# Kernel tuning notes

Measured on AMD Instinct MI355X. Metric: run time of the kernel, lower is better.

## Reference

```python
"""Hybrid diffusion / flow-matching backbone: DEPTH post-norm (DeepNorm) layers over latent tokens, with an
un-noised context prefix that passes through the same layer weights.

Inputs:  x (BATCH, SEQ, D_MODEL) noisy latent tokens on a GRID_W-wide grid (row = t // GRID_W, col = t % GRID_W);
         c (BATCH, D_MODEL) conditioning vector; ctx (BATCH, CTX_LEN, D_MODEL) context tokens;
         c_ctx (D_MODEL,) learned constant modulation vector for context tokens; per-layer weights stacked on a
         leading DEPTH axis.
Output:  latent stream (BATCH, SEQ, D_MODEL).
Each layer: adaLN-modulated parallel token mixers (chunked spatial-gating MLP, short gated conv, differential
attention with 2-D axial rotary, per-group 2-D Fourier mixing) merged by per-channel sigmoid gates and one output
projection; then an expert-choice SwiGLU mixture of experts. Residual: x <- LN(alpha * x + gate * sublayer).
"""
import math
import jax, jax.numpy as jnp
from jax import lax

D_MODEL = 1024
BATCH = 8
SEQ = 2048
DEPTH = 4

GRID_W = 64
CTX_LEN = 256
N_BRANCH = 4
CHUNK = 128
A_GROUPS = 4
A_GDIM = 64
A_WIDTH = A_GROUPS * A_GDIM
B_WIDTH = 256
CONV_W = 3
C_HEADS = 4
C_HDIM = 64
C_VDIM = 2 * C_HDIM
C_WIDTH = C_HEADS * C_VDIM
D_GROUPS = 4
D_GDIM = 64
D_WIDTH = D_GROUPS * D_GDIM
A_COLS = 2 * A_WIDTH
B_COLS = 3 * B_WIDTH
QK_COLS = C_HEADS * 2 * C_HDIM
V_COLS = C_HEADS * C_VDIM
IN_COLS = A_COLS + B_COLS + 2 * QK_COLS + V_COLS + D_WIDTH
SPLIT_AT = (A_COLS, A_COLS + B_COLS, A_COLS + B_COLS + QK_COLS, A_COLS + B_COLS + 2 * QK_COLS, A_COLS + B_COLS + 2 * QK_COLS + V_COLS)
N_EXPERTS = 16
CAP_FACTOR = 2
EXPERT_HIDDEN = 1024
Q_BLOCK = 128
ROPE_BASE = 10000.0
DN_ALPHA = (2 * DEPTH) ** 0.25
DN_BETA = (8 * DEPTH) ** -0.25
LN_EPS = 1e-5
RMS_EPS = 1e-5


def layer_norm(x, g=None, b=None):
    xf = x.astype(jnp.float32)
    mu = jnp.mean(xf, axis=-1, keepdims=True)
    var = jnp.mean(jnp.square(xf - mu), axis=-1, keepdims=True)
    y = (xf - mu) * lax.rsqrt(var + LN_EPS)
    if g is not None:
        y = y * g.astype(jnp.float32) + b.astype(jnp.float32)
    return y.astype(x.dtype)


def adaln_params(cond, w, b):
    m = jax.nn.silu(cond) @ w + b
    return jnp.split(m[..., None, :], 6, axis=-1)


def modulate(x, shift, scale):
    return layer_norm(x) * (1 + scale) + shift


def axial_rope_tables(n):
    rows = n // GRID_W
    t = jnp.arange(rows * GRID_W)
    row = (t // GRID_W).astype(jnp.float32)
    col = (t % GRID_W).astype(jnp.float32)
    half = C_HDIM // 2
    inv = ROPE_BASE ** (-jnp.arange(0, half, 2, dtype=jnp.float32) / half)
    ang = jnp.concatenate([row[:, None] * inv, col[:, None] * inv], axis=-1)
    return jnp.cos(ang), jnp.sin(ang)


def apply_rope(t, cos, sin):
    bsz, n, h, i, d = t.shape
    tp = t.astype(jnp.float32).reshape(bsz, n, h, i, d // 2, 2)
    cs = cos[None, :, None, None, :]
    sn = sin[None, :, None, None, :]
    x1, x2 = tp[..., 0], tp[..., 1]
    out = jnp.stack([x1 * cs - x2 * sn, x1 * sn + x2 * cs], axis=-1)
    return out.reshape(t.shape).astype(t.dtype)


def split_proj(z):
    za, zb, q, k, v, zd = jnp.split(z, SPLIT_AT, axis=-1)
    bsz, n = z.shape[:2]
    q = q.reshape(bsz, n, C_HEADS, 2, C_HDIM)
    k = k.reshape(bsz, n, C_HEADS, 2, C_HDIM)
    v = v.reshape(bsz, n, C_HEADS, C_VDIM)
    return za, zb, q, k, v, zd


def chunk_sgu(za, ln_g, ln_b, w_sp, b_sp):
    z = jax.nn.gelu(za)
    u, v = jnp.split(z, 2, axis=-1)
    v = layer_norm(v, ln_g, ln_b)
    bsz, n, _ = v.shape
    v = v.reshape(bsz, n // CHUNK, CHUNK, A_GROUPS, A_GDIM)
    mix = jnp.einsum('gpq,bcqgd->bcpgd', w_sp, v) + b_sp.T[:, :, None]
    return u * mix.reshape(bsz, n, A_WIDTH)


def short_conv_gate(zb, conv_w):
    gb, gc, xv = jnp.split(zb, 3, axis=-1)
    y = gc * xv
    yp = jnp.pad(y, ((0, 0), (1, 1), (0, 0)))
    conv = yp[:, :-2] * conv_w[0] + yp[:, 1:-1] * conv_w[1] + yp[:, 2:] * conv_w[2]
    return gb * conv


def fourier_mix(zd):
    bsz, n, _ = zd.shape
    zg = zd.astype(jnp.float32).reshape(bsz, n, D_GROUPS, D_GDIM)
    f = jnp.fft.fft2(zg, axes=(1, 3), norm='ortho')
    return jnp.real(f).astype(zd.dtype).reshape(bsz, n, D_WIDTH)


def diff_attention(q, k, v, lam):
    s = jnp.einsum('bqhid,bkhid->bhiqk', q.astype(jnp.float32), k.astype(jnp.float32)) * (C_HDIM ** -0.5)
    p = jax.nn.softmax(s, axis=-1)
    a = p[:, :, 0] - lam * p[:, :, 1]
    return jnp.einsum('bhqk,bkhe->bqhe', a, v.astype(jnp.float32)).astype(v.dtype)


def blocked_diff_attention(q, k, v, lam):
    bsz, n = q.shape[:2]
    nb = n // Q_BLOCK
    qb = jnp.moveaxis(q.reshape(bsz, nb, Q_BLOCK, C_HEADS, 2, C_HDIM), 1, 0)
    out = lax.map(lambda qq: diff_attention(qq, k, v, lam), qb)
    return jnp.moveaxis(out, 0, 1).reshape(bsz, n, C_HEADS, C_VDIM)


def diff_post(o, subln_g, lam_init):
    bsz, n = o.shape[:2]
    of = o.astype(jnp.float32)
    of = of * lax.rsqrt(jnp.mean(of * of, axis=-1, keepdims=True) + RMS_EPS) * subln_g.astype(jnp.float32) * (1.0 - lam_init)
    return of.astype(o.dtype).reshape(bsz, n, C_WIDTH)


def merged_mixers(h, za, zb, yc, zd, sgu_ln_g, sgu_ln_b, w_sp, b_sp, conv_w, w_gate, b_gate, w_pa, w_pb, w_pc, w_pd, w_o):
    ya = chunk_sgu(za, sgu_ln_g, sgu_ln_b, w_sp, b_sp)
    yb = short_conv_gate(zb, conv_w)
    yd = fourier_mix(zd)
    g = jax.nn.sigmoid(h @ w_gate + b_gate)
    ga, gb, gc, gd = jnp.split(g, N_BRANCH, axis=-1)
    m = ga * (ya @ w_pa) + gb * (yb @ w_pb) + gc * (yc @ w_pc) + gd * (yd @ w_pd)
    return m @ w_o


def expert_choice_moe(h, w_router, w_g, w_u, w_d):
    bsz, n, _ = h.shape
    cap = (CAP_FACTOR * n) // N_EXPERTS
    aff = jax.nn.softmax((h @ w_router).astype(jnp.float32), axis=-1)
    gate, idx = lax.top_k(jnp.swapaxes(aff, 1, 2), cap)
    bidx = jnp.arange(bsz)[:, None, None]
    xe = h[bidx, idx]
    hid = jax.nn.silu(jnp.einsum('becd,edf->becf', xe, w_g)) * jnp.einsum('becd,edf->becf', xe, w_u)
    ye = jnp.einsum('becf,efd->becd', hid, w_d) * gate[..., None].astype(h.dtype)
    return jnp.zeros_like(h).at[bidx, idx].add(ye)


def setup_inputs(seed: int = 0) -> dict:
    key = jax.random.key(seed)
    ks = iter(jax.random.split(key, 40))
    L, D, E, F = DEPTH, D_MODEL, N_EXPERTS, EXPERT_HIDDEN

    def nrm(shape, scale):
        return jax.random.normal(next(ks), shape, jnp.float32) * scale

    return {
        'x': nrm((BATCH, SEQ, D), 1.0),
        'c': nrm((BATCH, D), 1.0),
        'ctx': nrm((BATCH, CTX_LEN, D), 1.0),
        'c_ctx': nrm((D,), 1.0),
        'w_ada': nrm((L, D, 6 * D), 0.5 * D ** -0.5),
        'b_ada': nrm((L, 6 * D), 0.01),
        'w_in': nrm((L, D, IN_COLS), D ** -0.5),
        'w_gate': nrm((L, D, N_BRANCH * D), D ** -0.5),
        'b_gate': nrm((L, N_BRANCH * D), 0.01),
        'sgu_ln_g': 1.0 + nrm((L, A_WIDTH), 0.01),
        'sgu_ln_b': nrm((L, A_WIDTH), 0.01),
        'w_sp': nrm((L, A_GROUPS, CHUNK, CHUNK), CHUNK ** -0.5),
        'b_sp': 1.0 + nrm((L, A_GROUPS, CHUNK), 0.01),
        'conv_w': nrm((L, CONV_W, B_WIDTH), CONV_W ** -0.5),
        'lam_q1': nrm((L, C_HDIM), 0.1),
        'lam_k1': nrm((L, C_HDIM), 0.1),
        'lam_q2': nrm((L, C_HDIM), 0.1),
        'lam_k2': nrm((L, C_HDIM), 0.1),
        'subln_g': 1.0 + nrm((L, C_VDIM), 0.01),
        'w_pa': nrm((L, A_WIDTH, D), A_WIDTH ** -0.5),
        'w_pb': nrm((L, B_WIDTH, D), B_WIDTH ** -0.5),
        'w_pc': nrm((L, C_WIDTH, D), C_WIDTH ** -0.5),
        'w_pd': nrm((L, D_WIDTH, D), D_WIDTH ** -0.5),
        'w_o': nrm((L, D, D), DN_BETA * D ** -0.5),
        'ln1_g': 1.0 + nrm((L, D), 0.01),
        'ln1_b': nrm((L, D), 0.01),
        'w_router': nrm((L, D, E), D ** -0.5),
        'w_exp_gate': nrm((L, E, D, F), D ** -0.5),
        'w_exp_up': nrm((L, E, D, F), D ** -0.5),
        'w_exp_down': nrm((L, E, F, D), DN_BETA * F ** -0.5),
        'ln2_g': 1.0 + nrm((L, D), 0.01),
        'ln2_b': nrm((L, D), 0.01),
    }


def reference(x, c, ctx, c_ctx, w_ada, b_ada, w_in, w_gate, b_gate, sgu_ln_g, sgu_ln_b, w_sp, b_sp, conv_w, lam_q1, lam_k1, lam_q2, lam_k2, subln_g, w_pa, w_pb, w_pc, w_pd, w_o, ln1_g, ln1_b, w_router, w_exp_gate, w_exp_up, w_exp_down, ln2_g, ln2_b):
    xl, xc = x, ctx
    n = x.shape[1]
    cos, sin = axial_rope_tables(n)
    for l in range(DEPTH):
        last = l == DEPTH - 1
        lam_init = 0.8 - 0.6 * math.exp(-0.3 * l)
        lam = (jnp.exp(jnp.sum(lam_q1[l].astype(jnp.float32) * lam_k1[l].astype(jnp.float32)))
               - jnp.exp(jnp.sum(lam_q2[l].astype(jnp.float32) * lam_k2[l].astype(jnp.float32))) + lam_init)
        ada_l = adaln_params(c, w_ada[l], b_ada[l])
        ada_c = adaln_params(c_ctx, w_ada[l], b_ada[l])
        mix_w = (sgu_ln_g[l], sgu_ln_b[l], w_sp[l], b_sp[l], conv_w[l], w_gate[l], b_gate[l],
                 w_pa[l], w_pb[l], w_pc[l], w_pd[l], w_o[l])
        moe_w = (w_router[l], w_exp_gate[l], w_exp_up[l], w_exp_down[l])

        hl = modulate(xl, ada_l[0], ada_l[1])
        hc = modulate(xc, ada_c[0], ada_c[1])
        za, zb, q, k, v, zd = split_proj(hl @ w_in[l])
        zca, zcb, qc, kc, vc, zcd = split_proj(hc @ w_in[l])
        q = apply_rope(q, cos, sin)
        k = apply_rope(k, cos, sin)
        k_all = jnp.concatenate([kc, k], axis=1)
        v_all = jnp.concatenate([vc, v], axis=1)
        yc_l = diff_post(blocked_diff_attention(q, k_all, v_all, lam), subln_g[l], lam_init)
        mix_l = merged_mixers(hl, za, zb, yc_l, zd, *mix_w)
        xl = layer_norm(DN_ALPHA * xl + ada_l[2] * mix_l, ln1_g[l], ln1_b[l])

        if not last:
            yc_c = diff_post(diff_attention(qc, kc, vc, lam), subln_g[l], lam_init)
            mix_c = merged_mixers(hc, zca, zcb, yc_c, zcd, *mix_w)
            xc = layer_norm(DN_ALPHA * xc + ada_c[2] * mix_c, ln1_g[l], ln1_b[l])
            hc2 = modulate(xc, ada_c[3], ada_c[4])
            xc = layer_norm(DN_ALPHA * xc + ada_c[5] * expert_choice_moe(hc2, *moe_w), ln2_g[l], ln2_b[l])

        hl2 = modulate(xl, ada_l[3], ada_l[4])
        xl = layer_norm(DN_ALPHA * xl + ada_l[5] * expert_choice_moe(hl2, *moe_w), ln2_g[l], ln2_b[l])
    return xl
```

## Files before the change

### kernel.hip

```cpp
#include <hip/hip_runtime.h>
#include <cstdio>
#include <cstdint>

#ifndef MK_N_LAUNCHES
#define MK_N_LAUNCHES 1
#endif
#ifndef GEMM_FAST
#define GEMM_FAST 0
#endif

#define GAS __attribute__((address_space(1)))
#define LAS __attribute__((address_space(3)))
typedef unsigned short bf16;
typedef short bf16x8 __attribute__((ext_vector_type(8)));
typedef short s16x4 __attribute__((ext_vector_type(4)));
typedef float f32x4 __attribute__((ext_vector_type(4)));
typedef float f32x2 __attribute__((ext_vector_type(2)));
typedef float f32x16 __attribute__((ext_vector_type(16)));
typedef unsigned u32x4 __attribute__((ext_vector_type(4)));
typedef unsigned u32x2 __attribute__((ext_vector_type(2)));

constexpr int D = 1024, NB = 8, SEQ = 2048, CTXL = 256, NL = 4;
constexpr int RL = NB * SEQ, RC = NB * CTXL, R = RL + RC;
constexpr int ZC = 3328, YC = 1280, PC = 4096, M2C = 2048;
constexpr int NE = 16, CAPL = 256, CAPC = 32;
constexpr int HROWS = NE * NB * CAPL + NE * NB * CAPC;
constexpr float LN_EPS = 1e-5f, RMS_EPS = 1e-5f, DN_ALPHA = 1.6817928305074290f;

constexpr size_t MiB = 1u << 20;
constexpr size_t WS_CTL = 0, CTL_ZERO_BYTES = 1 * MiB;
constexpr size_t WS_ADA = 1 * MiB;
constexpr size_t WS_LAM = 2 * MiB;
constexpr size_t WS_WSPB = 2 * MiB + 4096;
constexpr size_t WS_ROPE = 3 * MiB;
constexpr size_t WS_FCTX = 4 * MiB;
constexpr size_t WS_AFF = 5 * MiB;
constexpr size_t WS_IDX = 7 * MiB;
constexpr size_t WS_GV = 7 * MiB + 512 * 1024;
constexpr size_t WS_INV = 8 * MiB;
constexpr size_t WS_FLAT = 10 * MiB;
constexpr size_t WS_ZT = 26 * MiB;
constexpr size_t WS_X = 44 * MiB;
constexpr size_t WS_HL = 116 * MiB;
constexpr size_t WS_Y = 152 * MiB;
constexpr size_t WS_R1 = 197 * MiB;
constexpr size_t WS_R2 = 314 * MiB;
constexpr size_t WS_W = 458 * MiB;
constexpr size_t WL_IN = 0, WL_G = 7 * MiB, WL_P = 15 * MiB, WL_O = 19 * MiB, WL_GU = 23 * MiB, WL_D = 87 * MiB, WL_STRIDE = 119 * MiB;
constexpr size_t WS_END = WS_W + 4 * WL_STRIDE;
constexpr int CW_BAR = 4096;

__device__ __forceinline__ unsigned cvt_pk_bf16(float lo, float hi) { unsigned r; asm volatile("v_cvt_pk_bf16_f32 %0, %1, %2" : "=v"(r) : "v"(lo), "v"(hi)); return r; }
__device__ __forceinline__ float bf2f(unsigned short b) { return __uint_as_float((unsigned)b << 16); }
__device__ __forceinline__ float bflo(unsigned w) { return __uint_as_float(w << 16); }
__device__ __forceinline__ float bfhi(unsigned w) { return __uint_as_float(w & 0xffff0000u); }
__device__ __forceinline__ unsigned short f2bf(float f) { return (unsigned short)(cvt_pk_bf16(f, 0.f) & 0xffffu); }
__device__ __forceinline__ float wave_sum(float v) {
#pragma unroll
    for (int o = 1; o < 64; o <<= 1) v += __shfl_xor(v, o);
    return v;
}
__device__ __forceinline__ int wave_sum_i(int v) {
#pragma unroll
    for (int o = 1; o < 64; o <<= 1) v += __shfl_xor(v, o);
    return v;
}
__device__ __forceinline__ float sigmoid_f(float x) { return __builtin_amdgcn_rcpf(1.f + __expf(-x)); }
__device__ __forceinline__ float gelu_tanh(float x) { const float y = 0.7978845608028654f * (x + 0.044715f * x * x * x); return x * sigmoid_f(2.f * y); }
#define LDS_WAIT() asm volatile("s_waitcnt lgkmcnt(0)" ::: "memory")
#define VM_WAIT() asm volatile("s_waitcnt vmcnt(0)" ::: "memory")

__device__ __forceinline__ int tid_opaque(int wv) { unsigned z = 0u; asm volatile("" : "+v"(z)); return wv * 64 + (int)__builtin_amdgcn_mbcnt_hi(~0u, __builtin_amdgcn_mbcnt_lo(~0u, z)); }
#define XB_TMO      128
#define XB_XCNT(j)  (256  + 64 * (j))
#define XB_XSUB(j)  (1280 + 64 * (j))
#define XB_XGEN(j)  (2304 + 64 * (j))
#define XB_TOP      3328
#define XB_TOPGEN   3392
#define XCD_BAR_WORDS 3456
#define XB_SPIN_CAP (1u << 22)
__device__ __forceinline__ unsigned xb_ld(unsigned* p)              { return __hip_atomic_load(p, __ATOMIC_RELAXED, __HIP_MEMORY_SCOPE_AGENT); }
__device__ __forceinline__ unsigned xb_add(unsigned* p, unsigned v) { return __hip_atomic_fetch_add(p, v, __ATOMIC_RELAXED, __HIP_MEMORY_SCOPE_AGENT); }
__device__ __forceinline__ unsigned xb_xcc_id() { return (unsigned)__builtin_amdgcn_s_getreg((3 << 11) | 20) & 0xFu; }
#define XB_SPIN(cond, bar) do { unsigned _sp = 0; while (cond) { __builtin_amdgcn_s_sleep(1); \
    if ((++_sp & 255u) == 0u) { if (xb_ld(&(bar)[XB_TMO])) break; if (_sp > XB_SPIN_CAP) { atomicAdd(&(bar)[XB_TMO], 1u); break; } } } } while (0)
struct XcdBarrier { unsigned* bar; unsigned x; volatile LAS unsigned* st; };
__device__ __forceinline__ XcdBarrier xcd_barrier_post(unsigned* bar, volatile LAS unsigned* st) {
    XcdBarrier b; b.bar = bar; b.x = xb_xcc_id(); b.st = st;
    if (threadIdx.x == 0) (void)xb_add(&bar[XB_XCNT(b.x)], 1u);
    return b;
}
__device__ __forceinline__ void xcd_barrier_complete(unsigned* bar, unsigned x, unsigned& nloc, unsigned& nx) {
    const unsigned G = gridDim.x * gridDim.y * gridDim.z;
    unsigned sum, cnt, mine, sp = 0u;
    for (;;) {
        sum = 0u; cnt = 0u; mine = 0u;
#pragma unroll
        for (unsigned j = 0; j < 16; ++j) { const unsigned c = xb_ld(&bar[XB_XCNT(j)]); sum += c; cnt += (c > 0u) ? 1u : 0u; mine = (j == x) ? c : mine; }
        if (sum == G) break;
        __builtin_amdgcn_s_sleep(1);
        if ((++sp & 255u) == 0u) { if (xb_ld(&bar[XB_TMO])) break; if (sp > XB_SPIN_CAP) { atomicAdd(&bar[XB_TMO], 1u); break; } }
    }
    nloc = mine > 0u ? mine : 1u; nx = cnt > 0u ? cnt : 1u;
}
__device__ __forceinline__ void xcd_barrier(const XcdBarrier& b, int wv) {
    asm volatile("s_waitcnt vmcnt(0)" ::: "memory");
    __syncthreads();
    if (tid_opaque(wv) == 0) {
        unsigned* bar = b.bar;
        __builtin_amdgcn_s_waitcnt(0);
        unsigned nloc = b.st[0], nx = b.st[1];
        if (nloc == 0u) { xcd_barrier_complete(bar, b.x, nloc, nx); b.st[0] = nloc; b.st[1] = nx; }
        const unsigned old = xb_add(&bar[XB_XSUB(b.x)], 1u);
        const unsigned gen = old / nloc;
        if (old + 1u == (gen + 1u) * nloc) {
            __builtin_amdgcn_fence(__ATOMIC_RELEASE, "agent");
            asm volatile("s_waitcnt vmcnt(0)" ::: "memory");
            const unsigned og = xb_add(&bar[XB_TOP], 1u);
            const unsigned tg = og / nx;
            if (og + 1u == (tg + 1u) * nx) xb_add(&bar[XB_TOPGEN], 1u);
            else XB_SPIN(xb_ld(&bar[XB_TOPGEN]) == tg, bar);
            __builtin_amdgcn_fence(__ATOMIC_ACQUIRE, "agent");
            xb_add(&bar[XB_XGEN(b.x)], 1u);
            asm volatile("s_waitcnt vmcnt(0)" ::: "memory");
        } else {
            XB_SPIN(xb_ld(&bar[XB_XGEN(b.x)]) == gen, bar);
            __builtin_amdgcn_fence(__ATOMIC_ACQUIRE, "agent");
            asm volatile("s_waitcnt vmcnt(0)" ::: "memory");
        }
    }
    __syncthreads();
}

struct Args { const float* in[32]; float* out; unsigned char* ws; int ph_lo, ph_hi; };
enum { I_X = 0, I_C, I_CTX, I_CCTX, I_WADA, I_BADA, I_WIN, I_WGATE, I_BGATE, I_SGUG, I_SGUB, I_WSP, I_BSP, I_CONVW, I_LQ1, I_LK1, I_LQ2, I_LK2, I_SUBLN,
       I_WPA, I_WPB, I_WPC, I_WPD, I_WO, I_LN1G, I_LN1B, I_WROUTER, I_WEG, I_WEU, I_WED, I_LN2G, I_LN2B };

__device__ __forceinline__ const Args& fresh_args() { auto p = (const __attribute__((address_space(4))) Args*)__builtin_amdgcn_kernarg_segment_ptr(); asm volatile("" : "+s"(p)); return *(const Args*)p; }
struct Unit { const bf16* A; const bf16* B; const int* gidx; int lda, ldb, K, pm, pn, aux; };
__device__ __forceinline__ int perm32(int rho) { const int n = rho >> 4, i = rho & 15; return 8 * (i >> 2) + 4 * n + (i & 3); }

template <class Epi, class Sched>
__device__ __forceinline__ void gemm_phase_simple(LAS unsigned char* lds, const Sched& S, const Epi& E, int wv) {
    const int tid = tid_opaque(wv), wid = __builtin_amdgcn_readfirstlane(tid >> 6), lane = tid & 63, wr = wid >> 2, wc = wid & 3, fr = lane & 15, fq = lane >> 4;
    Unit u;
    for (int i = 0; S.next(i, u); ++i) {
        f32x4 acc[2][2][4][2];
#pragma unroll
        for (int a = 0; a < 2; ++a)
#pragma unroll
            for (int b = 0; b < 2; ++b)
#pragma unroll
                for (int m = 0; m < 4; ++m)
#pragma unroll
                    for (int n = 0; n < 2; ++n) acc[a][b][m][n] = (f32x4){0.f, 0.f, 0.f, 0.f};
        unsigned ao[2][4], bo[2][2];
#pragma unroll
        for (int ai = 0; ai < 2; ++ai)
#pragma unroll
            for (int m = 0; m < 4; ++m) { const int r = ai * 128 + wr * 64 + m * 16 + fr; const unsigned gr = u.gidx ? (unsigned)u.gidx[r] : (unsigned)r; ao[ai][m] = gr * (unsigned)u.lda + fq * 8; }
#pragma unroll
        for (int bj = 0; bj < 2; ++bj)
#pragma unroll
            for (int n = 0; n < 2; ++n) { const int slot = n * 16 + fr; const int rr = Epi::PERM ? perm32(slot) : slot; bo[bj][n] = (unsigned)(bj * 128 + wc * 32 + rr) * (unsigned)u.ldb + fq * 8; }
        for (int k0 = 0; k0 < u.K; k0 += 64) {
#pragma unroll
            for (int ai = 0; ai < 2; ++ai) {
                bf16x8 At[4][2];
#pragma unroll
                for (int m = 0; m < 4; ++m)
#pragma unroll
                    for (int k = 0; k < 2; ++k) At[m][k] = *(const bf16x8*)(u.A + k0 + k * 32 + ao[ai][m]);
#pragma unroll
                for (int bj = 0; bj < 2; ++bj) {
                    bf16x8 Bf[2][2];
#pragma unroll
                    for (int n = 0; n < 2; ++n)
#pragma unroll
                        for (int k = 0; k < 2; ++k) Bf[n][k] = *(const bf16x8*)(u.B + k0 + k * 32 + bo[bj][n]);
#pragma unroll
                    for (int m = 0; m < 4; ++m)
#pragma unroll
                        for (int n = 0; n < 2; ++n)
#pragma unroll
                            for (int k = 0; k < 2; ++k) acc[ai][bj][m][n] = __builtin_amdgcn_mfma_f32_16x16x32_bf16(Bf[n][k], At[m][k], acc[ai][bj][m][n], 0, 0, 0);
                }
            }
        }
        E(acc, u, wr, wc, fr, fq);
    }
}


constexpr int HTB = 128 * 64 * 2, GATHER_OFF = 131072 + 1024;
__device__ __forceinline__ int lds_byte(int r, int c) { const int st = (r >> 4) * 2 + (c >> 5), rr = r & 15, cc = c & 31, ob = rr * 64 + cc * 2; return st * 1024 + (ob ^ (((ob >> 9) & 1) << 5)); }
__device__ __forceinline__ void stage_rc(int b, int& Rr, int& Cc) { const int st = b / 1024, sb = b % 1024, swz = sb ^ (((sb >> 9) & 1) << 5); Rr = (st >> 1) * 16 + swz / 64; Cc = (st & 1) * 32 + (swz % 64) / 2; }
template <class Epi, class Sched>
__device__ __forceinline__ void gemm_phase(LAS unsigned char* lds, const Sched& S, const Epi& E, int wv) {
    const int tid = tid_opaque(wv), wid = __builtin_amdgcn_readfirstlane(tid >> 6), lane = tid & 63, wr = wid >> 2, wc = wid & 3, fr = lane & 15, fq = lane >> 4;
    Unit cur, nxt; int ui = 0;
    if (!S.next(0, cur)) return;
    if (Sched::GATHER) {
        LAS int* gl = (LAS int*)(lds + GATHER_OFF);
        Unit t_;
        for (int i = 0; S.next(i, t_); ++i) if (tid < 256) gl[i * 256 + tid] = t_.gidx[tid];
        __syncthreads();
    }
    int sR[2], sC[2], sRb[2];
#pragma unroll
    for (int i = 0; i < 2; ++i) { int Rr, Cc; stage_rc(tid * 16 + i * 8192, Rr, Cc); sR[i] = Rr; sC[i] = Cc; sRb[i] = Epi::PERM ? ((Rr & ~31) + perm32(Rr & 31)) : Rr; }
    const unsigned ldsw = (unsigned)wid * 1024u;
    const int aoff = lds_byte(wr * 64 + fr, fq * 8), boff = lds_byte(wc * 32 + fr, fq * 8);
    unsigned vA[2][2], vB[2]; size_t hB;
#define G_OFFS(u_, ui_) do { _Pragma("unroll") for (int h_ = 0; h_ < 2; ++h_) _Pragma("unroll") for (int i_ = 0; i_ < 2; ++i_) { const int r_ = h_ * 128 + sR[i_]; \
        const unsigned gr_ = Sched::GATHER ? (unsigned)((LAS int*)(lds + GATHER_OFF))[(ui_) * 256 + r_] : (unsigned)r_; vA[h_][i_] = (gr_ * (unsigned)(u_).lda + (unsigned)sC[i_]) * 2u; } \
        _Pragma("unroll") for (int i_ = 0; i_ < 2; ++i_) vB[i_] = ((unsigned)sRb[i_] * (unsigned)(u_).ldb + (unsigned)sC[i_]) * 2u; hB = (size_t)(u_).ldb * 256; } while (0)
#define G_SA(b, h) (((b) * 2 + (h)) * HTB)
#define G_SB(b, h) ((4 + (b) * 2 + (h)) * HTB)
#define G_STAGE(bufoff, gbase, voff) do { _Pragma("unroll") for (int _i = 0; _i < 2; ++_i) \
        __builtin_amdgcn_global_load_lds((const unsigned*)((const char*)(gbase) + (voff)[_i]), (LAS unsigned*)(lds + (bufoff) + ldsw + _i * 8192), 16, 0, 0); } while (0)
#define G_LDA(dst, b, h) do { _Pragma("unroll") for (int m = 0; m < 4; ++m) _Pragma("unroll") for (int k = 0; k < 2; ++k) dst[m][k] = *(const LAS bf16x8*)(lds + G_SA(b, h) + aoff + m * 2048 + k * 1024); } while (0)
#define G_LDB(dst, b, h) do { _Pragma("unroll") for (int n = 0; n < 2; ++n) _Pragma("unroll") for (int k = 0; k < 2; ++k) dst[n][k] = *(const LAS bf16x8*)(lds + G_SB(b, h) + boff + n * 2048 + k * 1024); } while (0)
#define G_MMA(ai, bj, At_, Bt_) do { __builtin_amdgcn_s_setprio(1); _Pragma("unroll") for (int m = 0; m < 4; ++m) _Pragma("unroll") for (int n = 0; n < 2; ++n) _Pragma("unroll") for (int k = 0; k < 2; ++k) \
        acc[ai][bj][m][n] = __builtin_amdgcn_mfma_f32_16x16x32_bf16(Bt_[n][k], At_[m][k], acc[ai][bj][m][n], 0, 0, 0); __builtin_amdgcn_s_setprio(0); } while (0)
#define G_WAIT_V(n) asm volatile("s_waitcnt vmcnt(" #n ")" ::: "memory")
#define G_WAIT_L(n) asm volatile("s_waitcnt lgkmcnt(" #n ")" ::: "memory")
#define G_BAR __builtin_amdgcn_s_barrier()
#define G_SCHED __builtin_amdgcn_sched_barrier(0)
    f32x4 acc[2][2][4][2];
#pragma unroll
    for (int a = 0; a < 2; ++a)
#pragma unroll
        for (int b = 0; b < 2; ++b)
#pragma unroll
            for (int m = 0; m < 4; ++m)
#pragma unroll
                for (int n = 0; n < 2; ++n) acc[a][b][m][n] = (f32x4){0.f, 0.f, 0.f, 0.f};
    bf16x8 At[4][2], B0[2][2], B1[2][2];
    const char* cA = (const char*)cur.A; const char* cB = (const char*)cur.B;
    const size_t kstep = 128;
    G_OFFS(cur, 0);
    G_STAGE(G_SB(0, 0), cB, vB); G_STAGE(G_SB(0, 1), cB + hB, vB); G_STAGE(G_SA(0, 0), cA, vA[0]); G_STAGE(G_SA(0, 1), cA, vA[1]);
    if (wr == 1) G_BAR;
    G_WAIT_V(2); G_BAR;
    G_STAGE(G_SB(1, 0), cB + kstep, vB); G_STAGE(G_SA(1, 0), cA + kstep, vA[0]); G_STAGE(G_SB(1, 1), cB + hB + kstep, vB);
    G_WAIT_V(6); G_BAR;
    for (;;) {
        const bool has_next = S.next(ui + 1, nxt);
        const char* nA = has_next ? (const char*)nxt.A : cA; const char* nB = has_next ? (const char*)nxt.B : cB;
        const int nt = cur.K >> 6;
        for (int t = 0; t < nt; t += 2) {
            const bool last = (t == nt - 2);
            const char* a1 = cA + (size_t)(t + 1) * kstep;
            const char* a2 = last ? nA : cA + (size_t)(t + 2) * kstep; const char* b2 = last ? nB : cB + (size_t)(t + 2) * kstep;
            const char* a3 = a2 + kstep; const char* b3 = b2 + kstep;
            G_LDB(B0, 0, 0); G_LDB(B1, 0, 1); G_SCHED; G_LDA(At, 0, 0); G_STAGE(G_SA(1, 1), a1, vA[1]);
            if (last && has_next) G_OFFS(nxt, ui + 1);
            G_WAIT_V(8); G_WAIT_L(0); G_BAR; G_MMA(0, 0, At, B0); G_MMA(0, 1, At, B1); G_BAR; G_SCHED;
            G_LDA(At, 0, 1); G_STAGE(G_SB(0, 0), b2, vB); G_STAGE(G_SB(0, 1), b2 + hB, vB); G_STAGE(G_SA(0, 0), a2, vA[0]);
            G_WAIT_V(8); G_WAIT_L(0); G_BAR; G_MMA(1, 0, At, B0); G_MMA(1, 1, At, B1); G_BAR; G_SCHED;
            G_LDB(B0, 1, 0); G_LDB(B1, 1, 1); G_SCHED; G_LDA(At, 1, 0); G_STAGE(G_SA(0, 1), a2, vA[1]);
            G_WAIT_V(8); G_WAIT_L(0); G_BAR; G_MMA(0, 0, At, B0); G_MMA(0, 1, At, B1); G_BAR; G_SCHED;
            G_LDA(At, 1, 1); G_STAGE(G_SB(1, 0), b3, vB); G_STAGE(G_SB(1, 1), b3 + hB, vB); G_STAGE(G_SA(1, 0), a3, vA[0]);
            G_WAIT_V(8); G_WAIT_L(0); G_BAR; G_MMA(1, 0, At, B0); G_MMA(1, 1, At, B1); G_BAR; G_SCHED;
        }
        if (wr == 0) G_BAR;
        E(acc, cur, wr, wc, fr, fq);
        if (!has_next) break;
#pragma unroll
        for (int a = 0; a < 2; ++a)
#pragma unroll
            for (int b = 0; b < 2; ++b)
#pragma unroll
                for (int m = 0; m < 4; ++m)
#pragma unroll
                    for (int n = 0; n < 2; ++n) acc[a][b][m][n] = (f32x4){0.f, 0.f, 0.f, 0.f};
        cur = nxt; cA = nA; cB = nB; ++ui;
        if (wr == 1) G_BAR;
    }
    G_WAIT_V(0);
    G_BAR;
#undef G_OFFS
#undef G_SA
#undef G_SB
#undef G_STAGE
#undef G_LDA
#undef G_LDB
#undef G_MMA
#undef G_WAIT_V
#undef G_WAIT_L
#undef G_BAR
#undef G_SCHED
}

#define EPI_ROWS_BEGIN _Pragma("unroll") for (int ai = 0; ai < 2; ++ai) _Pragma("unroll") for (int m = 0; m < 4; ++m) { const int rl = ai * 128 + wr * 64 + m * 16 + fr;
#define EPI_ROWS_END }
__device__ __forceinline__ u32x4 pack8(const f32x4 a, const f32x4 b) { u32x4 w; w.x = cvt_pk_bf16(a[0], a[1]); w.y = cvt_pk_bf16(a[2], a[3]); w.z = cvt_pk_bf16(b[0], b[1]); w.w = cvt_pk_bf16(b[2], b[3]); return w; }
__device__ __forceinline__ void unpack8(const u32x4 w, float (&f)[8]) { f[0] = bflo(w.x); f[1] = bfhi(w.x); f[2] = bflo(w.y); f[3] = bfhi(w.y); f[4] = bflo(w.z); f[5] = bfhi(w.z); f[6] = bflo(w.w); f[7] = bfhi(w.w); }

struct EpiIn {
    static constexpr bool PERM = true;
    bf16* Z; bf16* ZT; const float* ropec; const float* ropes;
    __device__ __forceinline__ void operator()(const f32x4 (&acc)[2][2][4][2], const Unit& u, int wr, int wc, int fr, int fq) const {
        const int pn = u.pn; const bool lat = u.pm < 64;
        EPI_ROWS_BEGIN
            const int row = u.pm * 256 + rl;
#pragma unroll
            for (int bj = 0; bj < 2; ++bj) {
                const int col0 = pn * 256 + bj * 128 + wc * 32 + 8 * fq;
                f32x4 v0 = acc[ai][bj][m][0], v1 = acc[ai][bj][m][1];
                if (pn < 2) {
#pragma unroll
                    for (int j = 0; j < 4; ++j) { v0[j] = gelu_tanh(v0[j]); v1[j] = gelu_tanh(v1[j]); }
                } else if (pn >= 5 && pn <= 8 && lat) {
                    const int t = row & 2047, p0 = (col0 & 63) >> 1;
                    const f32x4 cs = *(const f32x4*)(ropec + t * 32 + p0), sn = *(const f32x4*)(ropes + t * 32 + p0);
                    const f32x4 a = v0, b = v1;
                    v0[0] = a[0] * cs[0] - a[1] * sn[0]; v0[1] = a[0] * sn[0] + a[1] * cs[0];
                    v0[2] = a[2] * cs[1] - a[3] * sn[1]; v0[3] = a[2] * sn[1] + a[3] * cs[1];
                    v1[0] = b[0] * cs[2] - b[1] * sn[2]; v1[1] = b[0] * sn[2] + b[1] * cs[2];
                    v1[2] = b[2] * cs[3] - b[3] * sn[3]; v1[3] = b[2] * sn[3] + b[3] * cs[3];
                }
                if (pn < 11) {
                    *(u32x4*)(Z + (size_t)row * ZC + col0) = pack8(v0, v1);
                } else {
                    const int cc = col0 - pn * 256;
#pragma unroll
                    for (int j = 0; j < 8; ++j) {
                        const float val = j < 4 ? v0[j & 3] : v1[j & 3];
                        size_t o;
                        if (lat) { const int b = row >> 11, n = row & 2047; o = ((size_t)(b * 256 + cc + j)) * 4096 + (pn == 12 ? 2048 : 0) + n; }
                        else { const int rc = row - RL, b = rc >> 8, n = rc & 255; o = (size_t)8 * 256 * 4096 + ((size_t)(b * 256 + cc + j)) * 512 + (pn == 12 ? 256 : 0) + n; }
                        ZT[o] = f2bf(val);
                    }
                }
            }
        EPI_ROWS_END
    }
};
struct EpiStoreBf16 {
    static constexpr bool PERM = true;
    bf16* O; int ldc;
    __device__ __forceinline__ void operator()(const f32x4 (&acc)[2][2][4][2], const Unit& u, int wr, int wc, int fr, int fq) const {
        EPI_ROWS_BEGIN
#pragma unroll
            for (int bj = 0; bj < 2; ++bj) { const int col0 = u.pn * 256 + bj * 128 + wc * 32 + 8 * fq;
                *(u32x4*)(O + (size_t)(u.aux + rl) * ldc + col0) = pack8(acc[ai][bj][m][0], acc[ai][bj][m][1]); }
        EPI_ROWS_END
    }
};
struct EpiGate {
    static constexpr bool PERM = true;
    const bf16* P; bf16* M2; const float* bgate;
    __device__ __forceinline__ void operator()(const f32x4 (&acc)[2][2][4][2], const Unit& u, int wr, int wc, int fr, int fq) const {
        const int p = u.pn >> 3, cb = (u.pn & 7) * 128 + wc * 32 + 8 * fq;
        float b0[8], b1[8];
        { const f32x4 x0 = *(const f32x4*)(bgate + (2 * p) * 1024 + cb), x1 = *(const f32x4*)(bgate + (2 * p) * 1024 + cb + 4), y0 = *(const f32x4*)(bgate + (2 * p + 1) * 1024 + cb), y1 = *(const f32x4*)(bgate + (2 * p + 1) * 1024 + cb + 4);
#pragma unroll
          for (int j = 0; j < 4; ++j) { b0[j] = x0[j]; b0[4 + j] = x1[j]; b1[j] = y0[j]; b1[4 + j] = y1[j]; } }
        EPI_ROWS_BEGIN
            const size_t row = (size_t)u.pm * 256 + rl;
            float p0[8], p1[8];
            unpack8(*(const u32x4*)(P + row * PC + (2 * p) * 1024 + cb), p0);
            unpack8(*(const u32x4*)(P + row * PC + (2 * p + 1) * 1024 + cb), p1);
            f32x4 o0, o1;
#pragma unroll
            for (int j = 0; j < 4; ++j) {
                o0[j] = sigmoid_f(acc[ai][0][m][0][j] + b0[j]) * p0[j] + sigmoid_f(acc[ai][1][m][0][j] + b1[j]) * p1[j];
                o1[j] = sigmoid_f(acc[ai][0][m][1][j] + b0[4 + j]) * p0[4 + j] + sigmoid_f(acc[ai][1][m][1][j] + b1[4 + j]) * p1[4 + j];
            }
            *(u32x4*)(M2 + row * M2C + p * 1024 + cb) = pack8(o0, o1);
        EPI_ROWS_END
    }
};
struct EpiF32 {
    static constexpr bool PERM = false;
    float* C; int ldc;
    __device__ __forceinline__ void operator()(const f32x4 (&acc)[2][2][4][2], const Unit& u, int wr, int wc, int fr, int fq) const {
        EPI_ROWS_BEGIN
            float* rowp = C + ((size_t)u.pm * 256 + rl) * ldc + u.pn * 256 + wc * 32 + 4 * fq;
#pragma unroll
            for (int bj = 0; bj < 2; ++bj)
#pragma unroll
                for (int n = 0; n < 2; ++n) *(f32x4*)(rowp + bj * 128 + n * 16) = acc[ai][bj][m][n];
        EPI_ROWS_END
    }
};
struct EpiSwiglu {
    static constexpr bool PERM = true;
    bf16* HID;
    __device__ __forceinline__ void operator()(const f32x4 (&acc)[2][2][4][2], const Unit& u, int wr, int wc, int fr, int fq) const {
        EPI_ROWS_BEGIN
            f32x4 o0, o1;
#pragma unroll
            for (int j = 0; j < 4; ++j) { const float g0 = acc[ai][0][m][0][j], g1 = acc[ai][0][m][1][j];
                o0[j] = g0 * sigmoid_f(g0) * acc[ai][1][m][0][j]; o1[j] = g1 * sigmoid_f(g1) * acc[ai][1][m][1][j]; }
            *(u32x4*)(HID + ((size_t)u.pm * 256 + rl) * 1024 + u.pn * 128 + wc * 32 + 8 * fq) = pack8(o0, o1);
        EPI_ROWS_END
    }
};
struct EpiDown {
    static constexpr bool PERM = true;
    bf16* YE; const float* GV;
    __device__ __forceinline__ void operator()(const f32x4 (&acc)[2][2][4][2], const Unit& u, int wr, int wc, int fr, int fq) const {
        EPI_ROWS_BEGIN
            const size_t row = (size_t)u.pm * 256 + rl; const float g = GV[row];
#pragma unroll
            for (int bj = 0; bj < 2; ++bj) *(u32x4*)(YE + row * 1024 + u.pn * 256 + bj * 128 + wc * 32 + 8 * fq) = pack8(acc[ai][bj][m][0] * g, acc[ai][bj][m][1] * g);
        EPI_ROWS_END
    }
};

struct SchedIn {
    static constexpr bool GATHER = false;
    const bf16* HL; const bf16* W; int G, c; bool last;
    __device__ __forceinline__ bool next(int i, Unit& u) const {
        const int idx = i * G + c; int pm, pn;
        if (!last) { if (idx >= 72 * 13) return false; pm = idx / 13; pn = idx % 13; }
        else { if (idx >= 64 * 13 + 32) return false; if (idx < 64 * 13) { pm = idx / 13; pn = idx % 13; } else { const int q = idx - 64 * 13; pm = 64 + (q >> 2); pn = 7 + (q & 3); } }
        u.A = HL + (size_t)pm * 256 * D; u.B = W + (size_t)pn * 256 * D; u.gidx = nullptr; u.lda = D; u.ldb = D; u.K = D; u.pm = pm; u.pn = pn; u.aux = 0; return true;
    }
};
struct SchedFourier {
    static constexpr bool GATHER = false;
    const bf16* FL; const bf16* FC; const bf16* ZT; int G, c; bool last;
    __device__ __forceinline__ bool next(int i, Unit& u) const {
        const int idx = i * G + c; if (idx >= (last ? 64 : 72)) return false;
        u.gidx = nullptr; u.pn = 4;
        if (idx < 64) { const int b = idx >> 3, pm = idx & 7; u.A = FL + (size_t)pm * 256 * 4096; u.B = ZT + (size_t)b * 256 * 4096; u.lda = 4096; u.ldb = 4096; u.K = 4096; u.pm = idx; u.aux = b * 2048 + pm * 256; }
        else { const int b = idx - 64; u.A = FC; u.B = ZT + (size_t)8 * 256 * 4096 + (size_t)b * 256 * 512; u.lda = 512; u.ldb = 512; u.K = 512; u.pm = idx; u.aux = RL + b * 256; }
        return true;
    }
};
struct SchedP {
    static constexpr bool GATHER = false;
    const bf16* Y; const bf16* W; int G, c, npan;
    __device__ __forceinline__ bool next(int i, Unit& u) const {
        const int idx = i * G + c; if (idx >= npan * 16) return false;
        const int pm = idx >> 4, q = idx & 15, br = q >> 2, pnl = q & 3;
        const int coff = br == 0 ? 0 : (br == 1 ? 256 : (br == 2 ? 512 : 1024));
        u.A = Y + (size_t)pm * 256 * YC + coff; u.B = W + ((size_t)br * 1024 + pnl * 256) * 512; u.gidx = nullptr; u.lda = YC; u.ldb = 512; u.K = br == 2 ? 512 : 256; u.pm = pm; u.pn = q; u.aux = pm * 256; return true;
    }
};
struct SchedGate {
    static constexpr bool GATHER = false;
    const bf16* HL; const bf16* W; int G, c, npan;
    __device__ __forceinline__ bool next(int i, Unit& u) const {
        const int idx = i * G + c; if (idx >= npan * 16) return false;
        const int pm = idx >> 4, tn = idx & 15;
        u.A = HL + (size_t)pm * 256 * D; u.B = W + (size_t)tn * 256 * D; u.gidx = nullptr; u.lda = D; u.ldb = D; u.K = D; u.pm = pm; u.pn = tn; u.aux = 0; return true;
    }
};
struct SchedWo {
    static constexpr bool GATHER = false;
    const bf16* M2; const bf16* W; int G, c, npan;
    __device__ __forceinline__ bool next(int i, Unit& u) const {
        const int idx = i * G + c; if (idx >= npan * 4) return false;
        const int pm = idx >> 2, pn = idx & 3;
        u.A = M2 + (size_t)pm * 256 * M2C; u.B = W + (size_t)pn * 256 * M2C; u.gidx = nullptr; u.lda = M2C; u.ldb = M2C; u.K = M2C; u.pm = pm; u.pn = pn; u.aux = 0; return true;
    }
};
struct SchedE1 {
    static constexpr bool GATHER = true;
    const bf16* HL; const bf16* W; const int* IDX; int G, c, npanel;
    __device__ __forceinline__ bool next(int i, Unit& u) const {
        const int idx = i * G + c; if (idx >= npanel * 8) return false;
        const int panel = idx >> 3, tn = idx & 7, e = panel < 128 ? (panel >> 3) : (panel - 128);
        u.A = HL; u.B = W + ((size_t)e * 2048 + tn * 256) * D; u.gidx = IDX + panel * 256; u.lda = D; u.ldb = D; u.K = D; u.pm = panel; u.pn = tn; u.aux = e; return true;
    }
};
struct SchedE2 {
    static constexpr bool GATHER = false;
    const bf16* HID; const bf16* W; int G, c, npanel;
    __device__ __forceinline__ bool next(int i, Unit& u) const {
        const int idx = i * G + c; if (idx >= npanel * 4) return false;
        const int panel = idx >> 2, pn = idx & 3, e = panel < 128 ? (panel >> 3) : (panel - 128);
        u.A = HID + (size_t)panel * 256 * 1024; u.B = W + ((size_t)e * 1024 + pn * 256) * 1024; u.gidx = nullptr; u.lda = 1024; u.ldb = 1024; u.K = 1024; u.pm = panel; u.pn = pn; u.aux = e; return true;
    }
};

constexpr int AT_SHM_V = 64 * 128 * 2, AT_SHM_K = 64 * 64 * 2;
#define KSWZ64(row, colB) ((row) * 128 + ((colB) ^ ((((row) >> 1) & 7) << 4)))
#define SBAR() __builtin_amdgcn_sched_barrier(0)
__device__ __forceinline__ int crow(int r, int hi) { return (r & 3) + 8 * (r >> 2) + 4 * hi; }
constexpr float AT_SCALE = 0.125f, AT_THR = 8.f;
__device__ __forceinline__ void partialSM(f32x16& p0, f32x16& p1, float& m_reg, float& mn, float& alpha) {
    constexpr float C = AT_SCALE * 1.4426950408889634f;
    float pmax = p0[0];
#pragma unroll
    for (int r = 1; r < 16; ++r) pmax = fmaxf(pmax, p0[r]);
#pragma unroll
    for (int r = 0; r < 16; ++r) pmax = fmaxf(pmax, p1[r]);
    { auto rr = __builtin_amdgcn_permlane32_swap(__float_as_uint(pmax), __float_as_uint(pmax), false, false);
      pmax = fmaxf(__uint_as_float(rr[0]), __uint_as_float(rr[1])); }
    if (__builtin_expect(__all(pmax - m_reg <= AT_THR / AT_SCALE), 1)) { mn = m_reg; alpha = 1.f; }
    else { mn = fmaxf(m_reg, pmax); alpha = __builtin_amdgcn_exp2f((m_reg - mn) * C); m_reg = mn; }
    const float mnC = -mn * C;
#pragma unroll
    for (int r = 0; r < 16; ++r) p0[r] = fmaf(p0[r], C, mnC);
#pragma unroll
    for (int r = 0; r < 16; ++r) p1[r] = fmaf(p1[r], C, mnC);
#pragma unroll
    for (int r = 0; r < 16; ++r) p0[r] = __builtin_amdgcn_exp2f(p0[r]);
}
__device__ __forceinline__ void finishSM(f32x16& p0, f32x16& p1, float alpha, float& l_reg, bf16x8& pa0, bf16x8& pa1, bf16x8& pa2, bf16x8& pa3) {
#pragma unroll
    for (int r = 0; r < 16; ++r) p1[r] = __builtin_amdgcn_exp2f(p1[r]);
    float ps = 0;
#pragma unroll
    for (int r = 0; r < 16; ++r) ps += p0[r];
#pragma unroll
    for (int r = 0; r < 16; ++r) ps += p1[r];
    { auto rr = __builtin_amdgcn_permlane32_swap(__float_as_uint(ps), __float_as_uint(ps), false, false);
      ps = __uint_as_float(rr[0]) + __uint_as_float(rr[1]); }
    l_reg = l_reg * alpha + ps;
#define PK4(P, BASE, OUT) do { unsigned a0 = cvt_pk_bf16(P[BASE + 0], P[BASE + 1]), a1 = cvt_pk_bf16(P[BASE + 2], P[BASE + 3]);   \
    unsigned b0 = cvt_pk_bf16(P[BASE + 4], P[BASE + 5]), b1 = cvt_pk_bf16(P[BASE + 6], P[BASE + 7]);                              \
    auto r0 = __builtin_amdgcn_permlane32_swap(a0, b0, false, false); auto r1 = __builtin_amdgcn_permlane32_swap(a1, b1, false, false); \
    u32x4 w = {r0[0], r1[0], r0[1], r1[1]}; OUT = *reinterpret_cast<bf16x8*>(&w); } while (0)
    PK4(p0, 0, pa0); PK4(p0, 8, pa1); PK4(p1, 0, pa2); PK4(p1, 8, pa3);
#undef PK4
}
__device__ __forceinline__ void qkt(f32x16& p0, f32x16& p1, const LAS char* Ks, const bf16x8 (&qr)[4], int r32, int hi) {
    p0 = f32x16{}; p1 = f32x16{};
#pragma unroll
    for (int d0 = 0; d0 < 4; ++d0) { const int cb = (d0 * 16 + hi * 8) * 2;
        const bf16x8 b0 = *(const LAS bf16x8*)(Ks + KSWZ64(r32, cb));
        const bf16x8 b1 = *(const LAS bf16x8*)(Ks + KSWZ64(32 + r32, cb));
        p0 = __builtin_amdgcn_mfma_f32_32x32x16_bf16(b0, qr[d0], p0, 0, 0, 0);
        p1 = __builtin_amdgcn_mfma_f32_32x32x16_bf16(b1, qr[d0], p1, 0, 0, 0); }
}
__device__ __forceinline__ int v_st(int k, int c) { const int kk = (k & ~0xC) | ((k & 4) << 1) | ((k & 8) >> 1); return ((kk >> 3) * 4 + (c >> 5)) * 512 + ((kk & 7) * 32 + (c & 31)) * 2; }
__device__ __forceinline__ int v_rd_base(int lane) { return ((lane & 3) << 3) | (((lane >> 2) & 3) << 6) | (((lane >> 4) & 1) << 5) | (((lane >> 5) & 1) << 8); }
constexpr int v_rd_off(int d0, int ks, int half) { return d0 * 512 + ks * 4096 + half * 2048; }
template <int OFF> __device__ __forceinline__ s16x4 tr_read(int vb) {
    s16x4 r; asm volatile("ds_read_b64_tr_b16 %0, %1 offset:%2" : "=&v"(r) : "v"(vb), "i"(OFF) : "memory"); return r;
}
template <int D0> __device__ __forceinline__ void pv_one(f32x16& od, int vb, bf16x8 pa0, bf16x8 pa1, bf16x8 pa2, bf16x8 pa3) {
    const s16x4 l0 = tr_read<v_rd_off(D0, 0, 0)>(vb), h0 = tr_read<v_rd_off(D0, 0, 1)>(vb), l1 = tr_read<v_rd_off(D0, 1, 0)>(vb), h1 = tr_read<v_rd_off(D0, 1, 1)>(vb);
    const s16x4 l2 = tr_read<v_rd_off(D0, 2, 0)>(vb), h2 = tr_read<v_rd_off(D0, 2, 1)>(vb), l3 = tr_read<v_rd_off(D0, 3, 0)>(vb), h3 = tr_read<v_rd_off(D0, 3, 1)>(vb);
    asm volatile("s_waitcnt lgkmcnt(0)" ::: "memory"); SBAR();
#define PK(L, H) (bf16x8){L[0], L[1], L[2], L[3], H[0], H[1], H[2], H[3]}
    od = __builtin_amdgcn_mfma_f32_32x32x16_bf16(pa0, PK(l0, h0), od, 0, 0, 0);
    od = __builtin_amdgcn_mfma_f32_32x32x16_bf16(pa1, PK(l1, h1), od, 0, 0, 0);
    od = __builtin_amdgcn_mfma_f32_32x32x16_bf16(pa2, PK(l2, h2), od, 0, 0, 0);
    od = __builtin_amdgcn_mfma_f32_32x32x16_bf16(pa3, PK(l3, h3), od, 0, 0, 0);
#undef PK
}
__device__ __forceinline__ void pv_d0(f32x16 (&o)[4], int vb, bf16x8 pa0, bf16x8 pa1, bf16x8 pa2, bf16x8 pa3) {
    pv_one<0>(o[0], vb, pa0, pa1, pa2, pa3); pv_one<1>(o[1], vb, pa0, pa1, pa2, pa3); pv_one<2>(o[2], vb, pa0, pa1, pa2, pa3); pv_one<3>(o[3], vb, pa0, pa1, pa2, pa3);
}
template <int pass> __device__ __forceinline__ void attn_pass(const bf16* Z, float* O1, int qrow0, int crow0, int lrow0, int ntc, int nt, int h, LAS char* lds, int wv) {
    const int tid = tid_opaque(wv), wid = tid >> 6, lane = tid & 63, r32 = lane & 31, hi = lane >> 5;
    LAS char* V_lds = lds; LAS char* K_lds = lds + 2 * AT_SHM_V;
    LAS float* ws = (LAS float*)(lds + 2 * AT_SHM_V + 2 * AT_SHM_K) + wid * 64; LAS float* li_l = ws; LAS float* al_l = ws + 32;
    const int sr = tid >> 4, sc = (tid & 15) * 8, vst0 = v_st(sr, sc), vst1 = v_st(32 + sr, sc);
    const int srk = tid >> 3, sck = (tid & 7) * 8;
    const int vgo0 = sr * ZC + sc, kgo0 = srk * ZC + sck, kst0 = KSWZ64(srk, sck * 2);
    const int vb0 = (int)(uintptr_t)V_lds + v_rd_base(lane);
    {
        float m_reg = -1e30f, l_reg = 0; f32x16 o[4] = {}; bf16x8 qr[4];
        const bf16* Qw = Z + (size_t)(qrow0 + wid * 32 + r32) * ZC + 1280 + h * 128 + pass * 64 + hi * 8;
#pragma unroll
        for (int d0 = 0; d0 < 4; ++d0) qr[d0] = *(const bf16x8*)(Qw + d0 * 16);
        const bf16* Kc = Z + 1792 + h * 128 + pass * 64; const bf16* Vc = Z + 2304 + h * 128;
        struct { bf16x8 vs0, vs1, ks0; } sr_[2];
#define KROW(t) ((t) < ntc ? crow0 + (t) * 64 : lrow0 + ((t) - ntc) * 64)
#define SLOAD(i, t) do { const size_t _r = (size_t)__builtin_amdgcn_readfirstlane(KROW(t)) * ZC; const bf16* _v = Vc + _r; const bf16* _k = Kc + _r; \
    sr_[i].vs0 = *(const bf16x8*)(_v + vgo0); sr_[i].vs1 = *(const bf16x8*)(_v + vgo0 + 32 * ZC); sr_[i].ks0 = *(const bf16x8*)(_k + kgo0); } while (0)
#define SWRITE(b, i) do { *(LAS bf16x8*)(V_lds + (b) * AT_SHM_V + vst0) = sr_[i].vs0; *(LAS bf16x8*)(V_lds + (b) * AT_SHM_V + vst1) = sr_[i].vs1; \
    *(LAS bf16x8*)(K_lds + (b) * AT_SHM_K + kst0) = sr_[i].ks0; } while (0)
#define SWAIT() asm volatile("s_waitcnt vmcnt(3)" ::: "memory")
#define RESC(a) do { if (__any((a) < 1.f)) { if (hi == 0) al_l[r32] = (a); asm volatile("s_waitcnt lgkmcnt(0)" ::: "memory"); \
    _Pragma("unroll") for (int d = 0; d < 4; ++d) _Pragma("unroll") for (int r = 0; r < 16; ++r) o[d][r] *= al_l[crow(r, hi)]; } } while (0)
        f32x16 pA0, pA1, pB0, pB1; float mnA, mnB, alA, alB; bf16x8 pa0, pa1, pa2, pa3;
        __syncthreads();
        SLOAD(0, 0); asm volatile("s_waitcnt vmcnt(0)" ::: "memory"); SWRITE(0, 0); __syncthreads();
        qkt(pA0, pA1, K_lds, qr, r32, hi); partialSM(pA0, pA1, m_reg, mnA, alA);
        SLOAD(1, 1); if (2 < nt) SLOAD(0, 2);
        SWAIT(); SWRITE(1, 1); __syncthreads();
        for (int j = 1; j + 1 < nt; j += 2) {
            SBAR(); qkt(pB0, pB1, K_lds + AT_SHM_K, qr, r32, hi);
            finishSM(pA0, pA1, alA, l_reg, pa0, pa1, pa2, pa3); SBAR();
            SLOAD(1, j + 2); SBAR();
            pv_d0(o, vb0, pa0, pa1, pa2, pa3); partialSM(pB0, pB1, m_reg, mnB, alB);
            __syncthreads(); SWAIT(); SWRITE(0, 0);
            RESC(alB); __syncthreads();
            SBAR(); qkt(pA0, pA1, K_lds, qr, r32, hi);
            finishSM(pB0, pB1, alB, l_reg, pa0, pa1, pa2, pa3); SBAR();
            if (j + 3 < nt) SLOAD(0, j + 3); SBAR();
            pv_d0(o, vb0 + AT_SHM_V, pa0, pa1, pa2, pa3); partialSM(pA0, pA1, m_reg, mnA, alA);
            __syncthreads(); SWAIT(); SWRITE(1, 1);
            RESC(alA); __syncthreads();
        }
        SBAR(); qkt(pB0, pB1, K_lds + AT_SHM_K, qr, r32, hi);
        finishSM(pA0, pA1, alA, l_reg, pa0, pa1, pa2, pa3); SBAR();
        pv_d0(o, vb0, pa0, pa1, pa2, pa3); partialSM(pB0, pB1, m_reg, mnB, alB);
        __syncthreads(); RESC(alB);
        finishSM(pB0, pB1, alB, l_reg, pa0, pa1, pa2, pa3); SBAR();
        pv_d0(o, vb0 + AT_SHM_V, pa0, pa1, pa2, pa3);
        if (hi == 0) li_l[r32] = l_reg; asm volatile("s_waitcnt lgkmcnt(0)" ::: "memory");
#pragma unroll
        for (int r = 0; r < 16; ++r) { const float rl_ = __builtin_amdgcn_rcpf(li_l[crow(r, hi)]);
#pragma unroll
            for (int d0 = 0; d0 < 4; ++d0) o[d0][r] *= rl_; }
        const int orow0 = qrow0 + wid * 32;
        float* Op = O1 + (size_t)pass * ((size_t)R * 512);
#pragma unroll
        for (int r = 0; r < 16; ++r)
#pragma unroll
            for (int d0 = 0; d0 < 4; ++d0) Op[(size_t)(orow0 + crow(r, hi)) * 512 + h * 128 + d0 * 32 + r32] = o[d0][r];
    }
#undef KROW
#undef SLOAD
#undef SWRITE
#undef SWAIT
#undef RESC
}
__device__ __forceinline__ void attn_combine(float* O1, bf16* Y, int qrow0, int h, float lam, float osc, const float* subg, int wv) {
    const int tid = tid_opaque(wv), wid = tid >> 6, lane = tid & 63;
    asm volatile("s_waitcnt vmcnt(0)" ::: "memory");
    {
        const float* O2 = O1 + (size_t)R * 512; const int orow0 = qrow0 + wid * 32;
        const float g0 = subg[lane] * osc, g1 = subg[64 + lane] * osc;
        for (int rr = 0; rr < 32; ++rr) {
            const size_t o_ = (size_t)(orow0 + rr) * 512 + h * 128 + lane;
            const float a0 = __hip_atomic_load(O1 + o_, __ATOMIC_RELAXED, __HIP_MEMORY_SCOPE_AGENT), a1 = __hip_atomic_load(O1 + o_ + 64, __ATOMIC_RELAXED, __HIP_MEMORY_SCOPE_AGENT);
            const float b0 = __hip_atomic_load(O2 + o_, __ATOMIC_RELAXED, __HIP_MEMORY_SCOPE_AGENT), b1 = __hip_atomic_load(O2 + o_ + 64, __ATOMIC_RELAXED, __HIP_MEMORY_SCOPE_AGENT);
            const float v0 = a0 - lam * b0, v1 = a1 - lam * b1;
            const float ss = wave_sum(v0 * v0 + v1 * v1);
            const float rs = 1.0f / sqrtf(ss * (1.f / 128.f) + RMS_EPS);
            bf16* yr = Y + (size_t)(orow0 + rr) * YC + 512 + h * 128 + lane;
            yr[0] = f2bf(v0 * rs * g0); yr[64] = f2bf(v1 * rs * g1);
        }
    }
}

__device__ __forceinline__ float dpp_row_sum(float v) {
    v += __int_as_float(__builtin_amdgcn_update_dpp(0, __float_as_int(v), 0xB1, 0xF, 0xF, true));
    v += __int_as_float(__builtin_amdgcn_update_dpp(0, __float_as_int(v), 0x4E, 0xF, 0xF, true));
    v += __int_as_float(__builtin_amdgcn_update_dpp(0, __float_as_int(v), 0x141, 0xF, 0xF, true));
    v += __int_as_float(__builtin_amdgcn_update_dpp(0, __float_as_int(v), 0x140, 0xF, 0xF, true));
    return v;
}
__device__ __forceinline__ float dpp_row_max(float v) {
    v = fmaxf(v, __int_as_float(__builtin_amdgcn_update_dpp(0, __float_as_int(v), 0xB1, 0xF, 0xF, true)));
    v = fmaxf(v, __int_as_float(__builtin_amdgcn_update_dpp(0, __float_as_int(v), 0x4E, 0xF, 0xF, true)));
    v = fmaxf(v, __int_as_float(__builtin_amdgcn_update_dpp(0, __float_as_int(v), 0x141, 0xF, 0xF, true)));
    v = fmaxf(v, __int_as_float(__builtin_amdgcn_update_dpp(0, __float_as_int(v), 0x140, 0xF, 0xF, true)));
    return v;
}
__device__ __forceinline__ float wave_sum_fast(float v) {
    v = dpp_row_sum(v);
    const float r0 = __int_as_float(__builtin_amdgcn_readlane(__float_as_int(v), 0)), r1 = __int_as_float(__builtin_amdgcn_readlane(__float_as_int(v), 16));
    const float r2 = __int_as_float(__builtin_amdgcn_readlane(__float_as_int(v), 32)), r3 = __int_as_float(__builtin_amdgcn_readlane(__float_as_int(v), 48));
    return (r0 + r1) + (r2 + r3);
}
__device__ __forceinline__ void row_stats(const f32x4 (&v)[4], float& mean, float& rstd) {
    float s = 0.f;
#pragma unroll
    for (int j = 0; j < 4; ++j) s += (v[j][0] + v[j][1]) + (v[j][2] + v[j][3]);
    mean = wave_sum_fast(s) * (1.f / D); float q = 0.f;
#pragma unroll
    for (int j = 0; j < 4; ++j) { const f32x4 d = v[j] - mean; q += (d[0] * d[0] + d[1] * d[1]) + (d[2] * d[2] + d[3] * d[3]); }
    rstd = 1.0f / sqrtf(wave_sum_fast(q) * (1.f / D) + LN_EPS);
}
template <bool WANT>
__device__ __forceinline__ void store_h(bf16* HLrow, const f32x4 (&v)[4], float mean, float rstd, const float* shift, const float* scale, int lane, f32x4 (&hv)[4]) {
#pragma unroll
    for (int j = 0; j < 4; ++j) { const int c = 4 * lane + 256 * j; const f32x4 sh = *(const f32x4*)(shift + c), sc = *(const f32x4*)(scale + c);
        const f32x4 h = (v[j] - mean) * rstd * (sc + 1.f) + sh; u32x2 w; w.x = cvt_pk_bf16(h[0], h[1]); w.y = cvt_pk_bf16(h[2], h[3]); *(u32x2*)(HLrow + c) = w; if (WANT) hv[j] = h; }
}
template <int MODE>
__device__ __forceinline__ void ph_ln(const Args& a, int l, bool last, LAS unsigned char* lds, int G, int wg, int wv) {
    const int tid = tid_opaque(wv), lane = tid & 63, wave = tid >> 6, gw = wg * 8 + wave, NGW = G * 8;
    float* X = (float*)(a.ws + WS_X); bf16* HL = (bf16*)(a.ws + WS_HL); const float* ADA = (const float*)(a.ws + WS_ADA);
    LAS float* wr_l = (LAS float*)lds;
    if (MODE == 1) {
        const float* wrt = a.in[I_WROUTER] + (size_t)l * D * NE;
        for (int i = tid; i < D * NE; i += 512) { const int k = i >> 4, e = i & 15; wr_l[e * D + k] = wrt[i]; }
        __syncthreads();
    }
    const int nrows = (MODE != 0 && last) ? RL : R;
    for (int row0 = gw * 2; row0 < nrows; row0 += NGW * 2) {
        const int bc = row0 < RL ? (row0 >> 11) : 8;
        f32x4 v[2][4]; float mean[2], rstd[2];
        if (MODE == 0) {
#pragma unroll
            for (int rr = 0; rr < 2; ++rr) { const int row = row0 + rr; const float* src = row < RL ? a.in[I_X] + (size_t)row * D : a.in[I_CTX] + (size_t)(row - RL) * D;
#pragma unroll
                for (int j = 0; j < 4; ++j) { v[rr][j] = *(const f32x4*)(src + 4 * lane + 256 * j); *(f32x4*)(X + (size_t)row * D + 4 * lane + 256 * j) = v[rr][j]; } }
            const float* ad = ADA + (size_t)(0 * 9 + bc) * 6144; f32x4 hv[4];
#pragma unroll
            for (int rr = 0; rr < 2; ++rr) { row_stats(v[rr], mean[rr], rstd[rr]); store_h<false>(HL + (size_t)(row0 + rr) * D, v[rr], mean[rr], rstd[rr], ad, ad + 1024, lane, hv); }
        } else {
            const float* ad = ADA + (size_t)(l * 9 + bc) * 6144;
            const float* gate = ad + (MODE == 1 ? 2048 : 5120);
            if (MODE == 1) {
                f32x4 tv[2][4];
#pragma unroll
                for (int rr = 0; rr < 2; ++rr) { const float* T = (const float*)(a.ws + WS_R2) + (size_t)(row0 + rr) * D;
#pragma unroll
                    for (int j = 0; j < 4; ++j) { const int c = 4 * lane + 256 * j; v[rr][j] = *(const f32x4*)(X + (size_t)(row0 + rr) * D + c); tv[rr][j] = *(const f32x4*)(T + c); } }
#pragma unroll
                for (int j = 0; j < 4; ++j) { const f32x4 gt = *(const f32x4*)(gate + 4 * lane + 256 * j);
#pragma unroll
                    for (int rr = 0; rr < 2; ++rr) v[rr][j] = v[rr][j] * DN_ALPHA + gt * tv[rr][j]; }
            } else {
                const bf16* YE = (const bf16*)(a.ws + WS_R2 + 72 * MiB);
                f32x4 mo[2][4];
#pragma unroll
                for (int rr = 0; rr < 2; ++rr) {
#pragma unroll
                    for (int j = 0; j < 4; ++j) { v[rr][j] = *(const f32x4*)(X + (size_t)(row0 + rr) * D + 4 * lane + 256 * j); mo[rr][j] = (f32x4){0.f, 0.f, 0.f, 0.f}; } }
                const int* INV = (const int*)(a.ws + WS_INV) + (size_t)row0 * 16;
                const int myinv = lane < 32 ? INV[lane] : -1;
                unsigned long long mask = __ballot(myinv >= 0);
                while (mask) { const int src = __builtin_ctzll(mask); mask &= mask - 1; const int r = __builtin_amdgcn_readlane(myinv, src);
                    u32x2 w[4];
#pragma unroll
                    for (int j = 0; j < 4; ++j) w[j] = *(const u32x2*)(YE + (size_t)r * 1024 + 4 * lane + 256 * j);
                    if (src < 16) {
#pragma unroll
                        for (int j = 0; j < 4; ++j) { mo[0][j][0] += bflo(w[j].x); mo[0][j][1] += bfhi(w[j].x); mo[0][j][2] += bflo(w[j].y); mo[0][j][3] += bfhi(w[j].y); }
                    } else {
#pragma unroll
                        for (int j = 0; j < 4; ++j) { mo[1][j][0] += bflo(w[j].x); mo[1][j][1] += bfhi(w[j].x); mo[1][j][2] += bflo(w[j].y); mo[1][j][3] += bfhi(w[j].y); }
                    } }
#pragma unroll
                for (int j = 0; j < 4; ++j) { const f32x4 gt = *(const f32x4*)(gate + 4 * lane + 256 * j);
#pragma unroll
                    for (int rr = 0; rr < 2; ++rr) v[rr][j] = v[rr][j] * DN_ALPHA + gt * mo[rr][j]; }
            }
#pragma unroll
            for (int rr = 0; rr < 2; ++rr) row_stats(v[rr], mean[rr], rstd[rr]);
            const float* g = a.in[MODE == 1 ? I_LN1G : I_LN2G] + l * D; const float* b = a.in[MODE == 1 ? I_LN1B : I_LN2B] + l * D;
#pragma unroll
            for (int j = 0; j < 4; ++j) { const int c = 4 * lane + 256 * j; const f32x4 gg = *(const f32x4*)(g + c), bb = *(const f32x4*)(b + c);
#pragma unroll
                for (int rr = 0; rr < 2; ++rr) { v[rr][j] = (v[rr][j] - mean[rr]) * rstd[rr] * gg + bb; *(f32x4*)(X + (size_t)(row0 + rr) * D + c) = v[rr][j];
                    if (MODE == 2 && last) *(f32x4*)(a.out + (size_t)(row0 + rr) * D + c) = v[rr][j]; } }
            if (MODE == 1 || !last) {
                const float* ad2 = MODE == 1 ? ad + 3072 : ADA + (size_t)((l + 1) * 9 + bc) * 6144;
#pragma unroll
                for (int rr = 0; rr < 2; ++rr) row_stats(v[rr], mean[rr], rstd[rr]);
#pragma unroll
                for (int rr = 0; rr < 2; ++rr) {
                    f32x4 hv[4];
                    store_h<MODE == 1>(HL + (size_t)(row0 + rr) * D, v[rr], mean[rr], rstd[rr], ad2, ad2 + 1024, lane, hv);
                    if (MODE == 1) {
                        float lg[16];
#pragma unroll
                        for (int e = 0; e < 16; ++e) { float s_ = 0.f;
#pragma unroll
                            for (int j = 0; j < 4; ++j) { const f32x4 w = *(const LAS f32x4*)(wr_l + e * D + 4 * lane + 256 * j); s_ += (hv[j][0] * w[0] + hv[j][1] * w[1]) + (hv[j][2] * w[2] + hv[j][3] * w[3]); }
                            lg[e] = dpp_row_sum(s_); }
                        float m_ = 0.f;
#pragma unroll
                        for (int e = 0; e < 16; ++e) m_ = ((lane & 15) == e) ? lg[e] : m_;
                        m_ += __shfl_xor(m_, 16); m_ += __shfl_xor(m_, 32);
                        const float mx = dpp_row_max(m_), ex = expf(m_ - mx), se = dpp_row_sum(ex);
                        float* AFF = (float*)(a.ws + WS_AFF); const int row = row0 + rr;
                        if (lane < 16) {
                            if (row < RL) AFF[((size_t)(row >> 11) * 16 + lane) * 2048 + (row & 2047)] = ex / se;
                            else { const int rc = row - RL; AFF[(size_t)8 * 16 * 2048 + ((size_t)(rc >> 8) * 16 + lane) * 256 + (rc & 255)] = ex / se; }
                        }
                    }
                }
            }
        }
    }
}

__device__ __forceinline__ int block_excl_scan(int v, LAS int* wtot, int lane, int wave, int& total) {
    int inc = v;
#pragma unroll
    for (int o = 1; o < 64; o <<= 1) { const int t = __shfl_up(inc, o); if (lane >= o) inc += t; }
    if (lane == 63) wtot[wave] = inc;
    __syncthreads();
    int base = 0, tot = 0;
#pragma unroll
    for (int w = 0; w < 8; ++w) { const int x = wtot[w]; tot += x; if (w < wave) base += x; }
    __syncthreads();
    total = tot; return base + inc - v;
}
__device__ __forceinline__ void ph_topk(const Args& a, bool last, LAS unsigned char* lds, int G, int wg, int wv) {
    const int tid = tid_opaque(wv), lane = tid & 63, wave = tid >> 6;
    LAS unsigned* cnt = (LAS unsigned*)lds; LAS int* wtot = (LAS int*)(lds + 256);
    const float* AFF = (const float*)(a.ws + WS_AFF); int* IDX = (int*)(a.ws + WS_IDX); float* GV = (float*)(a.ws + WS_GV); int* INV = (int*)(a.ws + WS_INV);
    const int nunits = last ? 128 : 256;
    for (int u = wg; u < nunits; u += G) {
        const bool lat = u < 128; const int b = lat ? (u >> 4) : ((u - 128) >> 4), e = u & 15;
        const int n = lat ? 2048 : 256, cap = lat ? CAPL : CAPC;
        const float* af = lat ? AFF + ((size_t)b * 16 + e) * 2048 : AFF + (size_t)8 * 16 * 2048 + ((size_t)b * 16 + e) * 256;
        const int rowbase = lat ? b * 2048 : RL + b * 256;
        const int hid0 = lat ? (e * 8 + b) * 256 : 32768 + e * 256 + b * 32;
        unsigned key[4]; const int t0 = 4 * tid;
        if (t0 < n) { const u32x4 kv = *(const u32x4*)(af + t0); key[0] = kv.x; key[1] = kv.y; key[2] = kv.z; key[3] = kv.w; } else { key[0] = key[1] = key[2] = key[3] = 0u; }
        if (tid < 32) cnt[tid] = 0u;
        __syncthreads();
        unsigned prefix = 0u; int rem = cap;
        for (int bit = 30; bit >= 0; --bit) {
            const unsigned want = (prefix >> bit) | 1u;
            int c = 0;
#pragma unroll
            for (int j = 0; j < 4; ++j) c += ((key[j] >> bit) == want) ? 1 : 0;
            c = wave_sum_i(c);
            if (lane == 0 && c) __hip_atomic_fetch_add(&cnt[bit], (unsigned)c, __ATOMIC_RELAXED, __HIP_MEMORY_SCOPE_WORKGROUP);
            __syncthreads();
            const int tot = (int)cnt[bit];
            if (tot >= rem) prefix |= (1u << bit); else rem -= tot;
        }
        int eqc = 0;
#pragma unroll
        for (int j = 0; j < 4; ++j) eqc += (key[j] == prefix) ? 1 : 0;
        int dummy; int eqb = block_excl_scan(eqc, wtot, lane, wave, dummy);
        bool sel[4]; int selc = 0;
#pragma unroll
        for (int j = 0; j < 4; ++j) { bool s = key[j] > prefix; if (key[j] == prefix) { s = eqb < rem; ++eqb; } sel[j] = s; selc += s ? 1 : 0; }
        int slot = block_excl_scan(selc, wtot, lane, wave, dummy);
        if (t0 < n) {
#pragma unroll
            for (int j = 0; j < 4; ++j) { const int row = rowbase + t0 + j;
                if (sel[j]) { IDX[hid0 + slot] = row; GV[hid0 + slot] = __uint_as_float(key[j]); INV[(size_t)row * 16 + e] = hid0 + slot; ++slot; }
                else INV[(size_t)row * 16 + e] = -1; }
        }
        __syncthreads();
    }
}

constexpr int VT_LD = 136;
__device__ __forceinline__ void ph_prep(const Args& a, int l, bool last, LAS unsigned char* lds, int G, int wg, int wv) {
    const int tid = tid_opaque(wv), lane = tid & 63, wave = __builtin_amdgcn_readfirstlane(tid >> 6), fr = lane & 15, fq = lane >> 4;
    const bf16* Z = (const bf16*)(a.ws + WS_R1); bf16* Y = (bf16*)(a.ws + WS_Y);
    const bf16* Wb = (const bf16*)(a.ws + WS_WSPB) + (size_t)l * 4 * 128 * 128;
    LAS bf16* vT = (LAS bf16*)lds;
    const int nch = last ? 128 : 144;
    for (int ck = wg; ck < nch; ck += G) {
        const int r0 = ck * 128;
        {
            float g[4], bb[4];
#pragma unroll
            for (int i = 0; i < 4; ++i) { g[i] = a.in[I_SGUG][l * 256 + lane + 64 * i]; bb[i] = a.in[I_SGUB][l * 256 + lane + 64 * i]; }
#pragma unroll 2
            for (int i2 = 0; i2 < 8; ++i2) { const int q = wave * 16 + i2 * 2;
                float x[2][4];
#pragma unroll
                for (int rr = 0; rr < 2; ++rr)
#pragma unroll
                    for (int i = 0; i < 4; ++i) x[rr][i] = bf2f(Z[(size_t)(r0 + q + rr) * ZC + 256 + lane + 64 * i]);
#pragma unroll
                for (int rr = 0; rr < 2; ++rr) {
                    const float mean = wave_sum_fast((x[rr][0] + x[rr][1]) + (x[rr][2] + x[rr][3])) * (1.f / 256.f);
#pragma unroll
                    for (int i = 0; i < 4; ++i) x[rr][i] -= mean;
                    const float var = wave_sum_fast((x[rr][0] * x[rr][0] + x[rr][1] * x[rr][1]) + (x[rr][2] * x[rr][2] + x[rr][3] * x[rr][3])) * (1.f / 256.f);
                    const float rstd = 1.0f / sqrtf(var + LN_EPS);
#pragma unroll
                    for (int i = 0; i < 4; ++i) x[rr][i] = x[rr][i] * rstd * g[i] + bb[i];
                }
#pragma unroll
                for (int i = 0; i < 4; ++i) *(LAS unsigned*)(vT + (lane + 64 * i) * VT_LD + q) = cvt_pk_bf16(x[0][i], x[1][i]);
            }
        }
        __syncthreads();
        {
            const int g = wave & 3, ph = wave >> 2;
            f32x4 acc[4][4];
#pragma unroll
            for (int ct = 0; ct < 4; ++ct)
#pragma unroll
                for (int pt = 0; pt < 4; ++pt) acc[ct][pt] = (f32x4){0.f, 0.f, 0.f, 0.f};
            const bf16* Wg = Wb + (size_t)(g * 128 + ph * 64 + fr) * 128 + fq * 8;
            const LAS bf16* vA = vT + (g * 64 + fr) * VT_LD + fq * 8;
#pragma unroll
            for (int kk = 0; kk < 4; ++kk) {
                bf16x8 af[4], bfm[4];
#pragma unroll
                for (int ct = 0; ct < 4; ++ct) af[ct] = *(const LAS bf16x8*)(vA + ct * 16 * VT_LD + kk * 32);
#pragma unroll
                for (int pt = 0; pt < 4; ++pt) bfm[pt] = *(const bf16x8*)(Wg + pt * 16 * 128 + kk * 32);
#pragma unroll
                for (int ct = 0; ct < 4; ++ct)
#pragma unroll
                    for (int pt = 0; pt < 4; ++pt) acc[ct][pt] = __builtin_amdgcn_mfma_f32_16x16x32_bf16(af[ct], bfm[pt], acc[ct][pt], 0, 0, 0);
            }
            const float* bsp = a.in[I_BSP] + (l * 4 + g) * 128;
#pragma unroll
            for (int pt = 0; pt < 4; ++pt) { const int p = ph * 64 + pt * 16 + fr; const float bias = bsp[p]; const size_t row = (size_t)(r0 + p);
#pragma unroll
                for (int ct = 0; ct < 4; ++ct) { const int c = g * 64 + ct * 16 + 4 * fq; const u32x2 uw = *(const u32x2*)(Z + row * ZC + c);
                    u32x2 o; o.x = cvt_pk_bf16(bflo(uw.x) * (acc[ct][pt][0] + bias), bfhi(uw.x) * (acc[ct][pt][1] + bias)); o.y = cvt_pk_bf16(bflo(uw.y) * (acc[ct][pt][2] + bias), bfhi(uw.y) * (acc[ct][pt][3] + bias));
                    *(u32x2*)(Y + row * YC + c) = o; } }
        }
        {
            const int c0 = (tid & 31) * 8, rr0 = tid >> 5; const int seqlen = r0 < RL ? 2048 : 256;
            float w0[8], w1[8], w2[8];
#pragma unroll
            for (int j = 0; j < 8; ++j) { w0[j] = a.in[I_CONVW][(l * 3 + 0) * 256 + c0 + j]; w1[j] = a.in[I_CONVW][(l * 3 + 1) * 256 + c0 + j]; w2[j] = a.in[I_CONVW][(l * 3 + 2) * 256 + c0 + j]; }
            for (int ps = 0; ps < 8; ++ps) { const int row = r0 + ps * 16 + rr0; const bf16* zr = Z + (size_t)row * ZC;
                const bool hp = (row % seqlen) != 0, hn = ((row + 1) % seqlen) != 0;
                float yc[8], yp[8], yn[8], gbv[8], t0[8], t1[8];
                unpack8(*(const u32x4*)(zr + 768 + c0), t0); unpack8(*(const u32x4*)(zr + 1024 + c0), t1);
#pragma unroll
                for (int j = 0; j < 8; ++j) yc[j] = t0[j] * t1[j];
                if (hp) { unpack8(*(const u32x4*)(zr - ZC + 768 + c0), t0); unpack8(*(const u32x4*)(zr - ZC + 1024 + c0), t1); }
#pragma unroll
                for (int j = 0; j < 8; ++j) yp[j] = hp ? t0[j] * t1[j] : 0.f;
                if (hn) { unpack8(*(const u32x4*)(zr + ZC + 768 + c0), t0); unpack8(*(const u32x4*)(zr + ZC + 1024 + c0), t1); }
#pragma unroll
                for (int j = 0; j < 8; ++j) yn[j] = hn ? t0[j] * t1[j] : 0.f;
                unpack8(*(const u32x4*)(zr + 512 + c0), gbv);
                f32x4 o0, o1;
#pragma unroll
                for (int j = 0; j < 4; ++j) { o0[j] = gbv[j] * (w0[j] * yp[j] + w1[j] * yc[j] + w2[j] * yn[j]); o1[j] = gbv[4 + j] * (w0[4 + j] * yp[4 + j] + w1[4 + j] * yc[4 + j] + w2[4 + j] * yn[4 + j]); }
                *(u32x4*)(Y + (size_t)row * YC + 256 + c0) = pack8(o0, o1);
            }
        }
        __syncthreads();
    }
}

__device__ __forceinline__ void ph_ada(const Args& a, LAS unsigned char* lds, int G, int wg, int wv) {
    const int tid = tid_opaque(wv);
    LAS float* sc = (LAS float*)lds; LAS float* red = sc + 9 * 1024;
    for (int i = tid; i < 9 * 1024; i += 512) { const int bc = i >> 10, k = i & 1023; const float v = bc < 8 ? a.in[I_C][bc * 1024 + k] : a.in[I_CCTX][k]; sc[i] = v / (1.f + expf(-v)); }
    __syncthreads();
    float* ADA = (float*)(a.ws + WS_ADA);
    for (int u = wg; u < 96; u += G) {
        const int l = u / 24, cb = u % 24, cl = tid & 255, col = cb * 256 + cl, kh = tid >> 8;
        const float* w = a.in[I_WADA] + (size_t)l * 1024 * 6144 + col;
        float acc[9];
#pragma unroll
        for (int bc = 0; bc < 9; ++bc) acc[bc] = 0.f;
#pragma unroll 8
        for (int k = kh * 512; k < kh * 512 + 512; ++k) { const float wv = w[(size_t)k * 6144];
#pragma unroll
            for (int bc = 0; bc < 9; ++bc) acc[bc] += sc[bc * 1024 + k] * wv; }
        if (kh == 1) {
#pragma unroll
            for (int bc = 0; bc < 9; ++bc) red[cl * 9 + bc] = acc[bc]; }
        __syncthreads();
        if (kh == 0) { const float bv = a.in[I_BADA][l * 6144 + col];
#pragma unroll
            for (int bc = 0; bc < 9; ++bc) ADA[(size_t)(l * 9 + bc) * 6144 + col] = acc[bc] + red[cl * 9 + bc] + bv; }
        __syncthreads();
    }
}
template <class RowMap>
__device__ __forceinline__ void transpose_item(const float* W, int ldw, int k0, int n0, const RowMap& rm, LAS float* scr, int lane) {
#pragma unroll 8
    for (int i = 0; i < 32; ++i) { const int kk = 2 * i + (lane >> 5); scr[kk * 33 + (lane & 31)] = W[(size_t)(k0 + kk) * ldw + n0 + (lane & 31)]; }
    LDS_WAIT(); asm volatile("" ::: "memory");
    const int c = lane & 7;
#pragma unroll
    for (int j = 0; j < 4; ++j) { const int n = (lane >> 3) + 8 * j; const LAS float* s = scr + (8 * c) * 33 + n;
        u32x4 o; o.x = cvt_pk_bf16(s[0 * 33], s[1 * 33]); o.y = cvt_pk_bf16(s[2 * 33], s[3 * 33]); o.z = cvt_pk_bf16(s[4 * 33], s[5 * 33]); o.w = cvt_pk_bf16(s[6 * 33], s[7 * 33]);
        *(u32x4*)(rm(n0 + n) + k0 + 8 * c) = o; }
    LDS_WAIT(); asm volatile("" ::: "memory");
}
__device__ __forceinline__ void ph_weights(const Args& a, LAS unsigned char* lds, int G, int wg, int wv) {
    const int tid = tid_opaque(wv), lane = tid & 63, wave = __builtin_amdgcn_readfirstlane(tid >> 6), gw = wg * 8 + wave, NGW = G * 8;
    LAS float* scr = (LAS float*)(lds + wave * 16384);
    constexpr int C0 = 1408, C1 = C0 + 2048, C2 = C1 + 128, C3 = C2 + 128, C4 = C3 + 256, C5 = C4 + 128, C6 = C5 + 512, C7 = C6 + 512, C8 = C7 + 8192, C9 = C8 + 8192, C10 = C9 + 8192;
    for (int it = gw; it < NL * C10; it += NGW) {
        const int l = it / C10, r = it % C10;
        unsigned char* wl = a.ws + WS_W + (size_t)l * WL_STRIDE;
        if (r < C0) { const int kb = r / 88, nb = r % 88; bf16* dst = (bf16*)(wl + WL_IN);
            transpose_item(a.in[I_WIN] + (size_t)l * D * 3072, 3072, kb * 64, nb * 32, [=](int n) { return dst + (size_t)n * D; }, scr, lane); }
        else if (r < C1) { const int q = r - C0, kb = q / 128, nb = q % 128; bf16* dst = (bf16*)(wl + WL_G);
            transpose_item(a.in[I_WGATE] + (size_t)l * D * 4096, 4096, kb * 64, nb * 32,
                           [=](int n) { const int br = n >> 10, cc = n & 1023; return dst + (size_t)(((br >> 1) * 8 + (cc >> 7)) * 256 + (br & 1) * 128 + (cc & 127)) * D; }, scr, lane); }
        else if (r < C5) { int q, br, K; if (r < C2) { q = r - C1; br = 0; K = 256; } else if (r < C3) { q = r - C2; br = 1; K = 256; } else if (r < C4) { q = r - C3; br = 2; K = 512; } else { q = r - C4; br = 3; K = 256; }
            const float* src = a.in[I_WPA + br] + (size_t)l * K * D; const int kb = q / 32, nb = q % 32; bf16* dst = (bf16*)(wl + WL_P) + (size_t)br * 1024 * 512;
            transpose_item(src, D, kb * 64, nb * 32, [=](int n) { return dst + (size_t)n * 512; }, scr, lane); }
        else if (r < C7) { const int q = (r - C5) & 511, half = (r - C5) >> 9, kb = q / 32, nb = q % 32; bf16* dst = (bf16*)(wl + WL_O) + half * 1024;
            transpose_item(a.in[I_WO] + (size_t)l * D * D, D, kb * 64, nb * 32, [=](int n) { return dst + (size_t)n * M2C; }, scr, lane); }
        else if (r < C9) { const int up = r >= C8 ? 1 : 0, q = r - (up ? C8 : C7), e = q >> 9, qq = q & 511, kb = qq / 32, nb = qq % 32; bf16* dst = (bf16*)(wl + WL_GU) + (size_t)e * 2048 * D;
            transpose_item(a.in[up ? I_WEU : I_WEG] + ((size_t)l * NE + e) * D * D, D, kb * 64, nb * 32, [=](int n) { return dst + (size_t)((n >> 7) * 256 + up * 128 + (n & 127)) * D; }, scr, lane); }
        else { const int q = r - C9, e = q >> 9, qq = q & 511, kb = qq / 32, nb = qq % 32; bf16* dst = (bf16*)(wl + WL_D) + (size_t)e * D * D;
            transpose_item(a.in[I_WED] + ((size_t)l * NE + e) * D * D, D, kb * 64, nb * 32, [=](int n) { return dst + (size_t)n * D; }, scr, lane); }
    }
    __syncthreads();
    LAS float* ct = (LAS float*)lds;
    LAS float* wt = ct + 2048;
    for (int i = tid; i < 2048; i += 512) ct[i] = cospif((float)i * (1.f / 1024.f));
    __syncthreads();
    {
        bf16* FL = (bf16*)(a.ws + WS_FLAT); bf16* FC = (bf16*)(a.ws + WS_FCTX);
        const float sL = 0.022097086912079608f  , sC = 0.0625f  ;
        for (size_t i = (size_t)wg * 512 + tid; i < (size_t)2048 * 4096; i += (size_t)G * 512) { const int k1 = (int)(i >> 12), kk = (int)(i & 4095);
            const int n = kk & 2047, m = (k1 * n) & 2047; const float v = kk < 2048 ? ct[m] : -ct[(m + 1536) & 2047];
            FL[i] = f2bf(v * sL); }
        for (int i = wg * 512 + tid; i < 256 * 512; i += G * 512) { const int k1 = i >> 9, kk = i & 511; const int n = kk & 255, m = ((k1 * n) & 255) * 8;
            const float v = kk < 256 ? ct[m] : -ct[(m + 1536) & 2047]; FC[i] = f2bf(v * sC); }
    }
    {
        bf16* wb = (bf16*)(a.ws + WS_WSPB);
        for (int i = wg * 512 + tid; i < NL * 4 * 128 * 128; i += G * 512) wb[i] = f2bf(a.in[I_WSP][i]);
    }
    {
        float* rc = (float*)(a.ws + WS_ROPE); float* rs = rc + 2048 * 32;
        for (int i = wg * 512 + tid; i < 2048 * 32; i += G * 512) { const int t = i >> 5, p = i & 31; const int j = p & 15;
            const float inv = powf(10000.0f, -(float)(2 * j) / 32.0f); const float pos = p < 16 ? (float)(t >> 6) : (float)(t & 63); const float ang = pos * inv;
            rc[i] = cosf(ang); rs[i] = sinf(ang); }
        if (wg == 0 && tid < NL) { const int l = tid; float s1 = 0.f, s2 = 0.f;
            for (int k = 0; k < 64; ++k) { s1 += a.in[I_LQ1][l * 64 + k] * a.in[I_LK1][l * 64 + k]; s2 += a.in[I_LQ2][l * 64 + k] * a.in[I_LK2][l * 64 + k]; }
            ((float*)(a.ws + WS_LAM))[l] = expf(s1) - expf(s2) + (0.8f - 0.6f * expf(-0.3f * (float)l)); }
    }
    for (int u = wg; u < NL * 64; u += G) {
        const int l = u >> 6, k0 = (u & 63) * 16;
        __syncthreads();
        for (int i = tid; i < 16 * 256; i += 512) wt[i] = a.in[I_WIN][((size_t)l * D + k0 + (i >> 8)) * 3072 + 2816 + (i & 255)];
        __syncthreads();
        const int o = tid, ty = o >> 8, g = (o >> 6) & 3, k2 = o & 63;
        float acc[16];
#pragma unroll
        for (int kr = 0; kr < 16; ++kr) acc[kr] = 0.f;
        for (int c = 0; c < 64; ++c) { const int m = ((k2 * c) & 63) * 32; const float tw = ty == 0 ? ct[m] : ct[(m + 1536) & 2047];
#pragma unroll
            for (int kr = 0; kr < 16; ++kr) acc[kr] += wt[kr * 256 + g * 64 + c] * tw; }
        bf16* dst = (bf16*)(a.ws + WS_W + (size_t)l * WL_STRIDE + WL_IN) + (size_t)(2816 + o) * D + k0;
        u32x4 w0, w1;
        w0.x = cvt_pk_bf16(acc[0] * 0.125f, acc[1] * 0.125f); w0.y = cvt_pk_bf16(acc[2] * 0.125f, acc[3] * 0.125f); w0.z = cvt_pk_bf16(acc[4] * 0.125f, acc[5] * 0.125f); w0.w = cvt_pk_bf16(acc[6] * 0.125f, acc[7] * 0.125f);
        w1.x = cvt_pk_bf16(acc[8] * 0.125f, acc[9] * 0.125f); w1.y = cvt_pk_bf16(acc[10] * 0.125f, acc[11] * 0.125f); w1.z = cvt_pk_bf16(acc[12] * 0.125f, acc[13] * 0.125f); w1.w = cvt_pk_bf16(acc[14] * 0.125f, acc[15] * 0.125f);
        *(u32x4*)dst = w0; *(u32x4*)(dst + 8) = w1;
    }
    __syncthreads();
}

constexpr int LDS_BYTES = 147456, MISC_OFF = 131072 + 320;
constexpr int NPH = 3 + NL * 10;
__global__ void __launch_bounds__(512, 2) fwd_kernel(Args a_unused) {
    extern __shared__ __attribute__((aligned(16))) unsigned char lds_raw[];
    LAS unsigned char* lds = (LAS unsigned char*)lds_raw;
    const int tid = threadIdx.x, G = gridDim.x, wg = blockIdx.x, wv = __builtin_amdgcn_readfirstlane(threadIdx.x >> 6);
    volatile LAS unsigned* MISC = (volatile LAS unsigned*)(lds + MISC_OFF);
    if (tid < 32) MISC[tid] = 0u;
    __syncthreads();
    XcdBarrier bar; bar.bar = nullptr; bar.x = 0; bar.st = nullptr;
    int lo, hi;
    { const Args& a = fresh_args(); unsigned* barw = (unsigned*)(a.ws + WS_CTL) + CW_BAR; bar.bar = barw; lo = a.ph_lo; hi = a.ph_hi;
      if (MK_N_LAUNCHES == 1) bar = xcd_barrier_post(barw, MISC + 8); }
#ifndef PHASE_MASK
#define PHASE_MASK 0xFFFFu
#endif
#define PM(j) (((PHASE_MASK) >> (j)) & 1)
#define IN(k) (lo <= (k) && (k) < hi)
#define SEAM(k) do { if (MK_N_LAUNCHES == 1 && IN((k) + 1)) { XcdBarrier b2_ = bar; asm volatile("" : "+s"(b2_.bar)); xcd_barrier(b2_, wv); } } while (0)
#ifndef MIX_MASK
#define MIX_MASK 7
#endif
#ifndef REP_MASK
#define REP_MASK 0
#endif
#define REPS(j) for (int rep_ = 0; rep_ < 1 + (((REP_MASK) >> (j)) & 1); ++rep_)
#define WSP(T, off) ((T*)(a.ws + (off)))
#define WLP(off) ((const bf16*)(a.ws + WS_W + (size_t)l * WL_STRIDE + (off)))

    if (PM(10) && IN(0)) { REPS(10) { const Args& a = fresh_args(); ph_ada(a, lds, G, wg, wv); __syncthreads(); ph_weights(a, lds, G, wg, wv); } SEAM(0); }
    if (PM(11) && IN(1)) { const Args& a = fresh_args(); ph_ln<0>(a, 0, false, lds, G, wg, wv); SEAM(1); }
#pragma unroll 1
    for (int l = 0; l < NL; ++l) {
        const bool last = (l == NL - 1); const int pb = 3 + l * 10; const int npan = last ? 64 : 72;
        if (PM(0) && IN(pb + 0)) {
            const Args& a = fresh_args();
            SchedIn S{WSP(const bf16, WS_HL), WLP(WL_IN), G, wg, last};
            EpiIn E{WSP(bf16, WS_R1), WSP(bf16, WS_ZT), WSP(const float, WS_ROPE), WSP(const float, WS_ROPE) + 2048 * 32};
            REPS(0) gemm_phase(lds, S, E, wv); SEAM(pb + 0);
        }
        if (PM(1) && IN(pb + 1)) {
            if (MIX_MASK & 1) REPS(12) {
                const Args& a = fresh_args();
                const float lam = WSP(const float, WS_LAM)[l]; const float osc = 1.0f - (0.8f - 0.6f * expf(-0.3f * (float)l));
                const float* subg = a.in[I_SUBLN] + l * 128;
                const bf16* Zb = WSP(const bf16, WS_R1); float* O1b = WSP(float, WS_R2); bf16* Yb = WSP(bf16, WS_Y);
                const int nun = last ? 256 : 288;
                for (int u = wg; u < nun; u += G) {
                    int qrow0, crow0, lrow0, nt, h;
                    if (u < 256) { const int b = u >> 5; h = (u >> 3) & 3; qrow0 = b * 2048 + (u & 7) * 256; crow0 = RL + b * 256; lrow0 = b * 2048; nt = 36; }
                    else { const int q = u - 256, b = q >> 2; h = q & 3; qrow0 = RL + b * 256; crow0 = qrow0; lrow0 = 0; nt = 4; }
                    attn_pass<0>(Zb, O1b, qrow0, crow0, lrow0, 4, nt, h, (LAS char*)lds, wv);
                    attn_pass<1>(Zb, O1b, qrow0, crow0, lrow0, 4, nt, h, (LAS char*)lds, wv);
                    attn_combine(O1b, Yb, qrow0, h, lam, osc, subg, wv);
                }
                __syncthreads();
            }
            if (MIX_MASK & 2) { const Args& a = fresh_args(); SchedFourier S{WSP(const bf16, WS_FLAT), WSP(const bf16, WS_FCTX), WSP(const bf16, WS_ZT), G, (wg + 128) % G, last}; EpiStoreBf16 E{WSP(bf16, WS_Y), YC}; REPS(13) gemm_phase(lds, S, E, wv); }
            __syncthreads();
            if (MIX_MASK & 4) REPS(14) { const Args& a = fresh_args(); ph_prep(a, l, last, lds, G, (wg + 64) % G, wv); }
            SEAM(pb + 1);
        }
        if (PM(2) && IN(pb + 2)) { const Args& a = fresh_args(); SchedP S{WSP(const bf16, WS_Y), WLP(WL_P), G, wg, npan}; EpiStoreBf16 E{WSP(bf16, WS_R2), PC}; REPS(2) gemm_phase(lds, S, E, wv); SEAM(pb + 2); }
        if (PM(3) && IN(pb + 3)) { const Args& a = fresh_args(); SchedGate S{WSP(const bf16, WS_HL), WLP(WL_G), G, wg, npan}; EpiGate E{WSP(const bf16, WS_R2), WSP(bf16, WS_R1), a.in[I_BGATE] + l * 4096}; REPS(3) gemm_phase(lds, S, E, wv); SEAM(pb + 3); }
        if (PM(4) && IN(pb + 4)) { const Args& a = fresh_args(); SchedWo S{WSP(const bf16, WS_R1), WLP(WL_O), G, wg, npan}; EpiF32 E{WSP(float, WS_R2), D}; REPS(4) gemm_phase(lds, S, E, wv); SEAM(pb + 4); }
        if (PM(5) && IN(pb + 5)) { const Args& a = fresh_args(); ph_ln<1>(a, l, last, lds, G, wg, wv); SEAM(pb + 5); }
        if (PM(6) && IN(pb + 6)) { const Args& a = fresh_args(); REPS(6) ph_topk(a, last, lds, G, wg, wv); SEAM(pb + 6); }
        if (PM(7) && IN(pb + 7)) { const Args& a = fresh_args(); SchedE1 S{WSP(const bf16, WS_HL), WLP(WL_GU), WSP(const int, WS_IDX), G, wg, last ? 128 : 144}; EpiSwiglu E{WSP(bf16, WS_R1)}; REPS(7) gemm_phase(lds, S, E, wv); SEAM(pb + 7); }
        if (PM(8) && IN(pb + 8)) { const Args& a = fresh_args(); SchedE2 S{WSP(const bf16, WS_R1), WLP(WL_D), G, wg, last ? 128 : 144}; EpiDown E{WSP(bf16, WS_R2 + 72 * MiB), WSP(const float, WS_GV)}; REPS(8) gemm_phase(lds, S, E, wv); SEAM(pb + 8); }
        if (PM(9) && IN(pb + 9)) { const Args& a = fresh_args(); ph_ln<2>(a, l, last, lds, G, wg, wv); if (!last) SEAM(pb + 9); }
    }
#undef IN
#undef SEAM
}

extern "C" void kernel_launch(void* const* d_in, const int* in_sizes, int n_in, void* d_out, int out_size, void* d_ws, size_t ws_size, hipStream_t stream) {
    static int grid = 0;
    if (grid == 0) {
        if (n_in != 32 || in_sizes[0] != RL * D || out_size != RL * D || ws_size < WS_END) { fprintf(stderr, "kernel_launch: unexpected shapes (n_in %d, in0 %d, out %d, ws %zu < %zu)\n", n_in, n_in > 0 ? in_sizes[0] : -1, out_size, ws_size, (size_t)WS_END); grid = -1; return; }
        int dev = 0, cus = 0, per_cu = 0;
        if (hipGetDevice(&dev) != hipSuccess || hipDeviceGetAttribute(&cus, hipDeviceAttributeMultiprocessorCount, dev) != hipSuccess) { grid = -1; return; }
        if (hipFuncSetAttribute((const void*)fwd_kernel, hipFuncAttributeMaxDynamicSharedMemorySize, LDS_BYTES) != hipSuccess) { fprintf(stderr, "kernel_launch: hipFuncSetAttribute failed\n"); grid = -1; return; }
        if (hipOccupancyMaxActiveBlocksPerMultiprocessor(&per_cu, (const void*)fwd_kernel, 512, LDS_BYTES) != hipSuccess || per_cu < 1) fprintf(stderr, "kernel_launch: occupancy query says %d\n", per_cu);
        (void)hipGetLastError();
        grid = cus;
    }
    if (grid < 0) return;
    if (hipMemsetAsync((char*)d_ws + WS_CTL, 0, CTL_ZERO_BYTES, stream) != hipSuccess) return;
    Args a{};
    for (int i = 0; i < 32; ++i) a.in[i] = (const float*)d_in[i];
    a.out = (float*)d_out; a.ws = (unsigned char*)d_ws;
#if MK_N_LAUNCHES == 1
    a.ph_lo = 0; a.ph_hi = NPH;
    hipLaunchKernelGGL(fwd_kernel, dim3(grid), dim3(512), LDS_BYTES, stream, a);
#else
    for (int p = 0; p < NPH; ++p) { if (p == 2) continue; a.ph_lo = p; a.ph_hi = p + 1; hipLaunchKernelGGL(fwd_kernel, dim3(grid), dim3(512), LDS_BYTES, stream, a); }
#endif
    const hipError_t le = hipPeekAtLastError();
    if (le != hipSuccess) fprintf(stderr, "kernel_launch: launch failed: %s\n", hipGetErrorName(le));
}
```

Baseline: 5.175 ms.

## Overlap per-layer weight conversion with GEMM tail holes and restructure gate/Fourier GEMMs

```diff
diff --git a/kernel.hip b/kernel.hip
--- a/kernel.hip
+++ b/kernel.hip
@@ -22,7 +22,7 @@
 
 constexpr int D = 1024, NB = 8, SEQ = 2048, CTXL = 256, NL = 4;
 constexpr int RL = NB * SEQ, RC = NB * CTXL, R = RL + RC;
-constexpr int ZC = 3328, YC = 1280, PC = 4096, M2C = 2048;
+constexpr int ZC = 3328, YC = 2048, PC = 4096, MC = 1024;
 constexpr int NE = 16, CAPL = 256, CAPC = 32;
 constexpr int HROWS = NE * NB * CAPL + NE * NB * CAPC;
 constexpr float LN_EPS = 1e-5f, RMS_EPS = 1e-5f, DN_ALPHA = 1.6817928305074290f;
@@ -43,10 +43,10 @@
 constexpr size_t WS_X = 44 * MiB;
 constexpr size_t WS_HL = 116 * MiB;
 constexpr size_t WS_Y = 152 * MiB;
-constexpr size_t WS_R1 = 197 * MiB;
-constexpr size_t WS_R2 = 314 * MiB;
-constexpr size_t WS_W = 458 * MiB;
-constexpr size_t WL_IN = 0, WL_G = 7 * MiB, WL_P = 15 * MiB, WL_O = 19 * MiB, WL_GU = 23 * MiB, WL_D = 87 * MiB, WL_STRIDE = 119 * MiB;
+constexpr size_t WS_R1 = 224 * MiB;
+constexpr size_t WS_R2 = 341 * MiB;
+constexpr size_t WS_W = 485 * MiB;
+constexpr size_t WL_IN = 0, WL_G = 7 * MiB, WL_P = 15 * MiB, WL_O = 23 * MiB, WL_GU = 25 * MiB, WL_D = 89 * MiB, WL_STRIDE = 121 * MiB;
 constexpr size_t WS_END = WS_W + 4 * WL_STRIDE;
 constexpr int CW_BAR = 4096;
 
@@ -350,26 +350,25 @@
     }
 };
 struct EpiGate {
-    static constexpr bool PERM = true;
-    const bf16* P; bf16* M2; const float* bgate;
+    static constexpr bool PERM = false;
+    const bf16* P; bf16* M; const float* bgate;
     __device__ __forceinline__ void operator()(const f32x4 (&acc)[2][2][4][2], const Unit& u, int wr, int wc, int fr, int fq) const {
-        const int p = u.pn >> 3, cb = (u.pn & 7) * 128 + wc * 32 + 8 * fq;
-        float b0[8], b1[8];
-        { const f32x4 x0 = *(const f32x4*)(bgate + (2 * p) * 1024 + cb), x1 = *(const f32x4*)(bgate + (2 * p) * 1024 + cb + 4), y0 = *(const f32x4*)(bgate + (2 * p + 1) * 1024 + cb), y1 = *(const f32x4*)(bgate + (2 * p + 1) * 1024 + cb + 4);
-#pragma unroll
-          for (int j = 0; j < 4; ++j) { b0[j] = x0[j]; b0[4 + j] = x1[j]; b1[j] = y0[j]; b1[4 + j] = y1[j]; } }
+        const int cb = u.pn * 64 + wc * 16 + 4 * fq;
+        f32x4 bias[2][2];
+#pragma unroll
+        for (int bj = 0; bj < 2; ++bj)
+#pragma unroll
+            for (int n = 0; n < 2; ++n) bias[bj][n] = *(const f32x4*)(bgate + (2 * bj + n) * 1024 + cb);
         EPI_ROWS_BEGIN
             const size_t row = (size_t)u.pm * 256 + rl;
-            float p0[8], p1[8];
-            unpack8(*(const u32x4*)(P + row * PC + (2 * p) * 1024 + cb), p0);
-            unpack8(*(const u32x4*)(P + row * PC + (2 * p + 1) * 1024 + cb), p1);
-            f32x4 o0, o1;
-#pragma unroll
-            for (int j = 0; j < 4; ++j) {
-                o0[j] = sigmoid_f(acc[ai][0][m][0][j] + b0[j]) * p0[j] + sigmoid_f(acc[ai][1][m][0][j] + b1[j]) * p1[j];
-                o1[j] = sigmoid_f(acc[ai][0][m][1][j] + b0[4 + j]) * p0[4 + j] + sigmoid_f(acc[ai][1][m][1][j] + b1[4 + j]) * p1[4 + j];
-            }
-            *(u32x4*)(M2 + row * M2C + p * 1024 + cb) = pack8(o0, o1);
+            f32x4 o = {0.f, 0.f, 0.f, 0.f};
+#pragma unroll
+            for (int bj = 0; bj < 2; ++bj)
+#pragma unroll
+                for (int n = 0; n < 2; ++n) { const u32x2 pw = *(const u32x2*)(P + row * PC + (2 * bj + n) * 1024 + cb); const f32x4 x = acc[ai][bj][m][n] + bias[bj][n];
+                    o[0] += sigmoid_f(x[0]) * bflo(pw.x); o[1] += sigmoid_f(x[1]) * bfhi(pw.x); o[2] += sigmoid_f(x[2]) * bflo(pw.y); o[3] += sigmoid_f(x[3]) * bfhi(pw.y); }
+            u32x2 w; w.x = cvt_pk_bf16(o[0], o[1]); w.y = cvt_pk_bf16(o[2], o[3]);
+            *(u32x2*)(M + row * MC + cb) = w;
         EPI_ROWS_END
     }
 };
@@ -425,10 +424,10 @@
     static constexpr bool GATHER = false;
     const bf16* FL; const bf16* FC; const bf16* ZT; int G, c; bool last;
     __device__ __forceinline__ bool next(int i, Unit& u) const {
-        const int idx = i * G + c; if (idx >= (last ? 64 : 72)) return false;
-        u.gidx = nullptr; u.pn = 4;
-        if (idx < 64) { const int b = idx >> 3, pm = idx & 7; u.A = FL + (size_t)pm * 256 * 4096; u.B = ZT + (size_t)b * 256 * 4096; u.lda = 4096; u.ldb = 4096; u.K = 4096; u.pm = idx; u.aux = b * 2048 + pm * 256; }
-        else { const int b = idx - 64; u.A = FC; u.B = ZT + (size_t)8 * 256 * 4096 + (size_t)b * 256 * 512; u.lda = 512; u.ldb = 512; u.K = 512; u.pm = idx; u.aux = RL + b * 256; }
+        const int idx = i * G + c; if (idx >= (last ? 256 : 264)) return false;
+        u.gidx = nullptr;
+        if (idx < 256) { const int b = idx >> 5, pm = (idx >> 2) & 7, sq = idx & 3; u.A = FL + (size_t)pm * 256 * 4096 + sq * 1024; u.B = ZT + (size_t)b * 256 * 4096 + sq * 1024; u.lda = 4096; u.ldb = 4096; u.K = 1024; u.pm = idx; u.pn = 4 + sq; u.aux = b * 2048 + pm * 256; }
+        else { const int b = idx - 256; u.A = FC; u.B = ZT + (size_t)8 * 256 * 4096 + (size_t)b * 256 * 512; u.lda = 512; u.ldb = 512; u.K = 512; u.pm = idx; u.pn = 4; u.aux = RL + b * 256; }
         return true;
     }
 };
@@ -439,7 +438,7 @@
         const int idx = i * G + c; if (idx >= npan * 16) return false;
         const int pm = idx >> 4, q = idx & 15, br = q >> 2, pnl = q & 3;
         const int coff = br == 0 ? 0 : (br == 1 ? 256 : (br == 2 ? 512 : 1024));
-        u.A = Y + (size_t)pm * 256 * YC + coff; u.B = W + ((size_t)br * 1024 + pnl * 256) * 512; u.gidx = nullptr; u.lda = YC; u.ldb = 512; u.K = br == 2 ? 512 : 256; u.pm = pm; u.pn = q; u.aux = pm * 256; return true;
+        u.A = Y + (size_t)pm * 256 * YC + coff; u.B = W + ((size_t)br * 1024 + pnl * 256) * 1024; u.gidx = nullptr; u.lda = YC; u.ldb = 1024; u.K = br == 2 ? 512 : (br == 3 && pm < 64 ? 1024 : 256); u.pm = pm; u.pn = q; u.aux = pm * 256; return true;
     }
 };
 struct SchedGate {
@@ -457,7 +456,7 @@
     __device__ __forceinline__ bool next(int i, Unit& u) const {
         const int idx = i * G + c; if (idx >= npan * 4) return false;
         const int pm = idx >> 2, pn = idx & 3;
-        u.A = M2 + (size_t)pm * 256 * M2C; u.B = W + (size_t)pn * 256 * M2C; u.gidx = nullptr; u.lda = M2C; u.ldb = M2C; u.K = M2C; u.pm = pm; u.pn = pn; u.aux = 0; return true;
+        u.A = M2 + (size_t)pm * 256 * MC; u.B = W + (size_t)pn * 256 * MC; u.gidx = nullptr; u.lda = MC; u.ldb = MC; u.K = MC; u.pm = pm; u.pn = pn; u.aux = 0; return true;
     }
 };
 struct SchedE1 {
@@ -671,10 +670,10 @@
     for (int j = 0; j < 4; ++j) { const int c = 4 * lane + 256 * j; const f32x4 sh = *(const f32x4*)(shift + c), sc = *(const f32x4*)(scale + c);
         const f32x4 h = (v[j] - mean) * rstd * (sc + 1.f) + sh; u32x2 w; w.x = cvt_pk_bf16(h[0], h[1]); w.y = cvt_pk_bf16(h[2], h[3]); *(u32x2*)(HLrow + c) = w; if (WANT) hv[j] = h; }
 }
-template <int MODE>
+template <int MODE, bool DUMMY = false>
 __device__ __forceinline__ void ph_ln(const Args& a, int l, bool last, LAS unsigned char* lds, int G, int wg, int wv) {
     const int tid = tid_opaque(wv), lane = tid & 63, wave = tid >> 6, gw = wg * 8 + wave, NGW = G * 8;
-    float* X = (float*)(a.ws + WS_X); bf16* HL = (bf16*)(a.ws + WS_HL); const float* ADA = (const float*)(a.ws + WS_ADA);
+    const float* X = (const float*)(a.ws + WS_X); float* Xo = DUMMY ? (float*)(a.ws + 970 * MiB) : (float*)(a.ws + WS_X); bf16* HL = DUMMY ? (bf16*)(a.ws + 1043 * MiB) : (bf16*)(a.ws + WS_HL); const float* ADA = (const float*)(a.ws + WS_ADA);
     LAS float* wr_l = (LAS float*)lds;
     if (MODE == 1) {
         const float* wrt = a.in[I_WROUTER] + (size_t)l * D * NE;
@@ -689,7 +688,7 @@
 #pragma unroll
             for (int rr = 0; rr < 2; ++rr) { const int row = row0 + rr; const float* src = row < RL ? a.in[I_X] + (size_t)row * D : a.in[I_CTX] + (size_t)(row - RL) * D;
 #pragma unroll
-                for (int j = 0; j < 4; ++j) { v[rr][j] = *(const f32x4*)(src + 4 * lane + 256 * j); *(f32x4*)(X + (size_t)row * D + 4 * lane + 256 * j) = v[rr][j]; } }
+                for (int j = 0; j < 4; ++j) { v[rr][j] = *(const f32x4*)(src + 4 * lane + 256 * j); *(f32x4*)(Xo + (size_t)row * D + 4 * lane + 256 * j) = v[rr][j]; } }
             const float* ad = ADA + (size_t)(0 * 9 + bc) * 6144; f32x4 hv[4];
 #pragma unroll
             for (int rr = 0; rr < 2; ++rr) { row_stats(v[rr], mean[rr], rstd[rr]); store_h<false>(HL + (size_t)(row0 + rr) * D, v[rr], mean[rr], rstd[rr], ad, ad + 1024, lane, hv); }
@@ -738,8 +737,8 @@
 #pragma unroll
             for (int j = 0; j < 4; ++j) { const int c = 4 * lane + 256 * j; const f32x4 gg = *(const f32x4*)(g + c), bb = *(const f32x4*)(b + c);
 #pragma unroll
-                for (int rr = 0; rr < 2; ++rr) { v[rr][j] = (v[rr][j] - mean[rr]) * rstd[rr] * gg + bb; *(f32x4*)(X + (size_t)(row0 + rr) * D + c) = v[rr][j];
-                    if (MODE == 2 && last) *(f32x4*)(a.out + (size_t)(row0 + rr) * D + c) = v[rr][j]; } }
+                for (int rr = 0; rr < 2; ++rr) { v[rr][j] = (v[rr][j] - mean[rr]) * rstd[rr] * gg + bb; *(f32x4*)(Xo + (size_t)(row0 + rr) * D + c) = v[rr][j];
+                    if (MODE == 2 && last) *(f32x4*)((DUMMY ? Xo + (size_t)R * D / 2 : a.out) + (size_t)(row0 + rr) * D + c) = v[rr][j]; } }
             if (MODE == 1 || !last) {
                 const float* ad2 = MODE == 1 ? ad + 3072 : ADA + (size_t)((l + 1) * 9 + bc) * 6144;
 #pragma unroll
@@ -760,7 +759,7 @@
                         for (int e = 0; e < 16; ++e) m_ = ((lane & 15) == e) ? lg[e] : m_;
                         m_ += __shfl_xor(m_, 16); m_ += __shfl_xor(m_, 32);
                         const float mx = dpp_row_max(m_), ex = expf(m_ - mx), se = dpp_row_sum(ex);
-                        float* AFF = (float*)(a.ws + WS_AFF); const int row = row0 + rr;
+                        float* AFF = DUMMY ? (float*)(a.ws + 1080 * MiB) : (float*)(a.ws + WS_AFF); const int row = row0 + rr;
                         if (lane < 16) {
                             if (row < RL) AFF[((size_t)(row >> 11) * 16 + lane) * 2048 + (row & 2047)] = ex / se;
                             else { const int rc = row - RL; AFF[(size_t)8 * 16 * 2048 + ((size_t)(rc >> 8) * 16 + lane) * 256 + (rc & 255)] = ex / se; }
@@ -949,8 +948,12 @@
 }
 template <class RowMap>
 __device__ __forceinline__ void transpose_item(const float* W, int ldw, int k0, int n0, const RowMap& rm, LAS float* scr, int lane) {
-#pragma unroll 8
-    for (int i = 0; i < 32; ++i) { const int kk = 2 * i + (lane >> 5); scr[kk * 33 + (lane & 31)] = W[(size_t)(k0 + kk) * ldw + n0 + (lane & 31)]; }
+    const int kr = lane >> 3, nq = lane & 7;
+    f32x4 v[8];
+#pragma unroll
+    for (int i = 0; i < 8; ++i) v[i] = *(const f32x4*)(W + (size_t)(k0 + 8 * i + kr) * ldw + n0 + 4 * nq);
+#pragma unroll
+    for (int i = 0; i < 8; ++i) { LAS float* d = scr + (8 * i + kr) * 33 + 4 * nq; d[0] = v[i][0]; d[1] = v[i][1]; d[2] = v[i][2]; d[3] = v[i][3]; }
     LDS_WAIT(); asm volatile("" ::: "memory");
     const int c = lane & 7;
 #pragma unroll
@@ -959,28 +962,38 @@
         *(u32x4*)(rm(n0 + n) + k0 + 8 * c) = o; }
     LDS_WAIT(); asm volatile("" ::: "memory");
 }
-__device__ __forceinline__ void ph_weights(const Args& a, LAS unsigned char* lds, int G, int wg, int wv) {
-    const int tid = tid_opaque(wv), lane = tid & 63, wave = __builtin_amdgcn_readfirstlane(tid >> 6), gw = wg * 8 + wave, NGW = G * 8;
+constexpr int CV_ITEMS = 1408 + 2048 + 128 + 128 + 256 + 512 + 512 + 3 * 8192;
+__device__ __forceinline__ void convert_items(const Args& a, LAS unsigned char* lds, int l, int lo, int hi, int wrank, int nw, int wv) {
+    const int tid = tid_opaque(wv), lane = tid & 63, wave = __builtin_amdgcn_readfirstlane(tid >> 6);
     LAS float* scr = (LAS float*)(lds + wave * 16384);
-    constexpr int C0 = 1408, C1 = C0 + 2048, C2 = C1 + 128, C3 = C2 + 128, C4 = C3 + 256, C5 = C4 + 128, C6 = C5 + 512, C7 = C6 + 512, C8 = C7 + 8192, C9 = C8 + 8192, C10 = C9 + 8192;
-    for (int it = gw; it < NL * C10; it += NGW) {
-        const int l = it / C10, r = it % C10;
+    constexpr int C0 = 1408, C1 = C0 + 2048, C2 = C1 + 128, C3 = C2 + 128, C4 = C3 + 256, C5 = C4 + 512, C6 = C5 + 512, C7 = C6, C8 = C7 + 8192, C9 = C8 + 8192, C10 = C9 + 8192;
+    static_assert(C10 == CV_ITEMS, "item count");
+    for (int r = lo + wrank; r < hi; r += nw) {
         unsigned char* wl = a.ws + WS_W + (size_t)l * WL_STRIDE;
         if (r < C0) { const int kb = r / 88, nb = r % 88; bf16* dst = (bf16*)(wl + WL_IN);
             transpose_item(a.in[I_WIN] + (size_t)l * D * 3072, 3072, kb * 64, nb * 32, [=](int n) { return dst + (size_t)n * D; }, scr, lane); }
         else if (r < C1) { const int q = r - C0, kb = q / 128, nb = q % 128; bf16* dst = (bf16*)(wl + WL_G);
             transpose_item(a.in[I_WGATE] + (size_t)l * D * 4096, 4096, kb * 64, nb * 32,
-                           [=](int n) { const int br = n >> 10, cc = n & 1023; return dst + (size_t)(((br >> 1) * 8 + (cc >> 7)) * 256 + (br & 1) * 128 + (cc & 127)) * D; }, scr, lane); }
-        else if (r < C5) { int q, br, K; if (r < C2) { q = r - C1; br = 0; K = 256; } else if (r < C3) { q = r - C2; br = 1; K = 256; } else if (r < C4) { q = r - C3; br = 2; K = 512; } else { q = r - C4; br = 3; K = 256; }
-            const float* src = a.in[I_WPA + br] + (size_t)l * K * D; const int kb = q / 32, nb = q % 32; bf16* dst = (bf16*)(wl + WL_P) + (size_t)br * 1024 * 512;
-            transpose_item(src, D, kb * 64, nb * 32, [=](int n) { return dst + (size_t)n * 512; }, scr, lane); }
-        else if (r < C7) { const int q = (r - C5) & 511, half = (r - C5) >> 9, kb = q / 32, nb = q % 32; bf16* dst = (bf16*)(wl + WL_O) + half * 1024;
-            transpose_item(a.in[I_WO] + (size_t)l * D * D, D, kb * 64, nb * 32, [=](int n) { return dst + (size_t)n * M2C; }, scr, lane); }
+                           [=](int n) { const int br = n >> 10, cc = n & 1023; return dst + (size_t)((cc >> 6) * 256 + (br >> 1) * 128 + ((cc >> 4) & 3) * 32 + (br & 1) * 16 + (cc & 15)) * D; }, scr, lane); }
+        else if (r < C5) { int q, br, K, rep = 0; if (r < C2) { q = r - C1; br = 0; K = 256; } else if (r < C3) { q = r - C2; br = 1; K = 256; } else if (r < C4) { q = r - C3; br = 2; K = 512; } else { q = (r - C4) & 127; rep = (r - C4) >> 7; br = 3; K = 256; }
+            const float* src = a.in[I_WPA + br] + (size_t)l * K * D; const int kb = q / 32, nb = q % 32; bf16* dst = (bf16*)(wl + WL_P) + (size_t)br * 1024 * 1024 + rep * 256;
+            transpose_item(src, D, kb * 64, nb * 32, [=](int n) { return dst + (size_t)n * 1024; }, scr, lane); }
+        else if (r < C7) { const int q = r - C5, kb = q / 32, nb = q % 32; bf16* dst = (bf16*)(wl + WL_O);
+            transpose_item(a.in[I_WO] + (size_t)l * D * D, D, kb * 64, nb * 32, [=](int n) { return dst + (size_t)n * MC; }, scr, lane); }
         else if (r < C9) { const int up = r >= C8 ? 1 : 0, q = r - (up ? C8 : C7), e = q >> 9, qq = q & 511, kb = qq / 32, nb = qq % 32; bf16* dst = (bf16*)(wl + WL_GU) + (size_t)e * 2048 * D;
             transpose_item(a.in[up ? I_WEU : I_WEG] + ((size_t)l * NE + e) * D * D, D, kb * 64, nb * 32, [=](int n) { return dst + (size_t)((n >> 7) * 256 + up * 128 + (n & 127)) * D; }, scr, lane); }
         else { const int q = r - C9, e = q >> 9, qq = q & 511, kb = qq / 32, nb = qq % 32; bf16* dst = (bf16*)(wl + WL_D) + (size_t)e * D * D;
             transpose_item(a.in[I_WED] + ((size_t)l * NE + e) * D * D, D, kb * 64, nb * 32, [=](int n) { return dst + (size_t)n * D; }, scr, lane); }
     }
+}
+__device__ __forceinline__ void conv_hole(const Args& a, LAS unsigned char* lds, int lnext, int lo, int hi, int U, int G, int wg, int wv) {
+    const int rem = U % G; if (rem == 0 || wg < rem) return;
+    const int wave = __builtin_amdgcn_readfirstlane(tid_opaque(wv) >> 6);
+    convert_items(a, lds, lnext, lo, hi, (wg - rem) * 8 + wave, (G - rem) * 8, wv);
+}
+__device__ __forceinline__ void ph_weights(const Args& a, LAS unsigned char* lds, int G, int wg, int wv) {
+    const int tid = tid_opaque(wv), lane = tid & 63, wave = __builtin_amdgcn_readfirstlane(tid >> 6);
+    convert_items(a, lds, 0, 0, CV_ITEMS, wg * 8 + wave, G * 8, wv);
     __syncthreads();
     LAS float* ct = (LAS float*)lds;
     LAS float* wt = ct + 2048;
@@ -1034,7 +1047,8 @@
 __global__ void __launch_bounds__(512, 2) fwd_kernel(Args a_unused) {
     extern __shared__ __attribute__((aligned(16))) unsigned char lds_raw[];
     LAS unsigned char* lds = (LAS unsigned char*)lds_raw;
-    const int tid = threadIdx.x, G = gridDim.x, wg = blockIdx.x, wv = __builtin_amdgcn_readfirstlane(threadIdx.x >> 6);
+    const int tid = threadIdx.x, G = gridDim.x, wv = __builtin_amdgcn_readfirstlane(threadIdx.x >> 6);
+    const int wg = (G % 8 == 0) ? (int)(blockIdx.x % 8) * (G / 8) + (int)(blockIdx.x / 8) : (int)blockIdx.x;
     volatile LAS unsigned* MISC = (volatile LAS unsigned*)(lds + MISC_OFF);
     if (tid < 32) MISC[tid] = 0u;
     __syncthreads();
@@ -1047,7 +1061,7 @@
 #endif
 #define PM(j) (((PHASE_MASK) >> (j)) & 1)
 #define IN(k) (lo <= (k) && (k) < hi)
-#define SEAM(k) do { if (MK_N_LAUNCHES == 1 && IN((k) + 1)) { XcdBarrier b2_ = bar; asm volatile("" : "+s"(b2_.bar)); xcd_barrier(b2_, wv); } } while (0)
+#define SEAM(k) do { if (MK_N_LAUNCHES == 1 && IN((k) + 1)) { XcdBarrier b2_ = bar; asm volatile("" : "+s"(b2_.bar)); xcd_barrier(b2_, wv); if ((REP_MASK >> 15) & 1) xcd_barrier(b2_, wv); } } while (0)
 #ifndef MIX_MASK
 #define MIX_MASK 7
 #endif
@@ -1067,7 +1081,7 @@
             const Args& a = fresh_args();
             SchedIn S{WSP(const bf16, WS_HL), WLP(WL_IN), G, wg, last};
             EpiIn E{WSP(bf16, WS_R1), WSP(bf16, WS_ZT), WSP(const float, WS_ROPE), WSP(const float, WS_ROPE) + 2048 * 32};
-            REPS(0) gemm_phase(lds, S, E, wv); SEAM(pb + 0);
+            REPS(0) gemm_phase(lds, S, E, wv); if (!last) conv_hole(a, lds, l + 1, 0, 4096, 936, G, wg, wv); SEAM(pb + 0);
         }
         if (PM(1) && IN(pb + 1)) {
             if (MIX_MASK & 1) REPS(12) {
@@ -1086,19 +1100,19 @@
                 }
                 __syncthreads();
             }
-            if (MIX_MASK & 2) { const Args& a = fresh_args(); SchedFourier S{WSP(const bf16, WS_FLAT), WSP(const bf16, WS_FCTX), WSP(const bf16, WS_ZT), G, (wg + 128) % G, last}; EpiStoreBf16 E{WSP(bf16, WS_Y), YC}; REPS(13) gemm_phase(lds, S, E, wv); }
+            if (MIX_MASK & 2) { const Args& a = fresh_args(); SchedFourier S{WSP(const bf16, WS_FLAT), WSP(const bf16, WS_FCTX), WSP(const bf16, WS_ZT), G, wg, last}; EpiStoreBf16 E{WSP(bf16, WS_Y), YC}; REPS(13) gemm_phase(lds, S, E, wv); }
             __syncthreads();
-            if (MIX_MASK & 4) REPS(14) { const Args& a = fresh_args(); ph_prep(a, l, last, lds, G, (wg + 64) % G, wv); }
+            if (MIX_MASK & 4) REPS(14) { const Args& a = fresh_args(); ph_prep(a, l, last, lds, G, (wg + G - 40) % G, wv); }
             SEAM(pb + 1);
         }
         if (PM(2) && IN(pb + 2)) { const Args& a = fresh_args(); SchedP S{WSP(const bf16, WS_Y), WLP(WL_P), G, wg, npan}; EpiStoreBf16 E{WSP(bf16, WS_R2), PC}; REPS(2) gemm_phase(lds, S, E, wv); SEAM(pb + 2); }
-        if (PM(3) && IN(pb + 3)) { const Args& a = fresh_args(); SchedGate S{WSP(const bf16, WS_HL), WLP(WL_G), G, wg, npan}; EpiGate E{WSP(const bf16, WS_R2), WSP(bf16, WS_R1), a.in[I_BGATE] + l * 4096}; REPS(3) gemm_phase(lds, S, E, wv); SEAM(pb + 3); }
-        if (PM(4) && IN(pb + 4)) { const Args& a = fresh_args(); SchedWo S{WSP(const bf16, WS_R1), WLP(WL_O), G, wg, npan}; EpiF32 E{WSP(float, WS_R2), D}; REPS(4) gemm_phase(lds, S, E, wv); SEAM(pb + 4); }
-        if (PM(5) && IN(pb + 5)) { const Args& a = fresh_args(); ph_ln<1>(a, l, last, lds, G, wg, wv); SEAM(pb + 5); }
+        if (PM(3) && IN(pb + 3)) { const Args& a = fresh_args(); SchedGate S{WSP(const bf16, WS_HL), WLP(WL_G), G, wg, npan}; EpiGate E{WSP(const bf16, WS_R2), WSP(bf16, WS_R1), a.in[I_BGATE] + l * 4096}; REPS(3) gemm_phase(lds, S, E, wv); if (!last) conv_hole(a, lds, l + 1, 4096, 9984, 1152, G, wg, wv); SEAM(pb + 3); }
+        if (PM(4) && IN(pb + 4)) { const Args& a = fresh_args(); SchedWo S{WSP(const bf16, WS_R1), WLP(WL_O), G, wg, npan}; EpiF32 E{WSP(float, WS_R2), D}; REPS(4) gemm_phase(lds, S, E, wv); if (!last) conv_hole(a, lds, l + 1, 9984, 17408, 288, G, wg, wv); SEAM(pb + 4); }
+        if (PM(5) && IN(pb + 5)) { const Args& a = fresh_args(); if ((REP_MASK >> 5) & 1) { ph_ln<1, true>(a, l, last, lds, G, wg, wv); __syncthreads(); } ph_ln<1>(a, l, last, lds, G, wg, wv); SEAM(pb + 5); }
         if (PM(6) && IN(pb + 6)) { const Args& a = fresh_args(); REPS(6) ph_topk(a, last, lds, G, wg, wv); SEAM(pb + 6); }
-        if (PM(7) && IN(pb + 7)) { const Args& a = fresh_args(); SchedE1 S{WSP(const bf16, WS_HL), WLP(WL_GU), WSP(const int, WS_IDX), G, wg, last ? 128 : 144}; EpiSwiglu E{WSP(bf16, WS_R1)}; REPS(7) gemm_phase(lds, S, E, wv); SEAM(pb + 7); }
-        if (PM(8) && IN(pb + 8)) { const Args& a = fresh_args(); SchedE2 S{WSP(const bf16, WS_R1), WLP(WL_D), G, wg, last ? 128 : 144}; EpiDown E{WSP(bf16, WS_R2 + 72 * MiB), WSP(const float, WS_GV)}; REPS(8) gemm_phase(lds, S, E, wv); SEAM(pb + 8); }
-        if (PM(9) && IN(pb + 9)) { const Args& a = fresh_args(); ph_ln<2>(a, l, last, lds, G, wg, wv); if (!last) SEAM(pb + 9); }
+        if (PM(7) && IN(pb + 7)) { const Args& a = fresh_args(); SchedE1 S{WSP(const bf16, WS_HL), WLP(WL_GU), WSP(const int, WS_IDX), G, wg, last ? 128 : 144}; EpiSwiglu E{WSP(bf16, WS_R1)}; REPS(7) gemm_phase(lds, S, E, wv); if (!last) conv_hole(a, lds, l + 1, 17408, 22144, 1152, G, wg, wv); SEAM(pb + 7); }
+        if (PM(8) && IN(pb + 8)) { const Args& a = fresh_args(); SchedE2 S{WSP(const bf16, WS_R1), WLP(WL_D), G, wg, last ? 128 : 144}; EpiDown E{WSP(bf16, WS_R2 + 72 * MiB), WSP(const float, WS_GV)}; REPS(8) gemm_phase(lds, S, E, wv); if (!last) conv_hole(a, lds, l + 1, 22144, CV_ITEMS, 576, G, wg, wv); SEAM(pb + 8); }
+        if (PM(9) && IN(pb + 9)) { const Args& a = fresh_args(); if ((REP_MASK >> 9) & 1) { ph_ln<2, true>(a, l, last, lds, G, wg, wv); __syncthreads(); } ph_ln<2>(a, l, last, lds, G, wg, wv); if (!last) SEAM(pb + 9); }
     }
 #undef IN
 #undef SEAM
```

After: 4.931 ms. 4.7% less time.
